# Performance work log

Measured on AMD Instinct MI355X. Metric: run time of the kernel, lower is better.

The kernel has to match this reference:

```python
"""Hybrid decoder block: parallel gated differential-attention and gated-linear-attention branches.

Inputs: x (BATCH, SEQ, D_MODEL) float32 plus learned parameters (per-layer tensors stacked on a
leading DEPTH axis). Sixteen learned meta tokens are prepended (positions 0..15), the layer stack
runs over SEQ+16 positions causally, a final RMSNorm is applied and the meta positions are dropped.
Output: (BATCH, SEQ, D_MODEL).
"""
import math
import jax, jax.numpy as jnp
from jax import lax
import numpy as np

D_MODEL = 1024
BATCH = 4
SEQ = 4096
DEPTH = 1

N_META = 16
ROPE_THETA = 500000.0
NORM_EPS = 1e-5

DA_HEADS = 8
DA_HEAD_DIM = 64
DA_V_DIM = 2 * DA_HEAD_DIM
DA_QK_WIDTH = DA_HEADS * 2 * DA_HEAD_DIM
DA_WIDTH = DA_HEADS * DA_V_DIM
DA_ROT_DIM = DA_HEAD_DIM // 4
Q_BLOCK = 128

GLA_HEADS = 4
GLA_KEY_DIM = D_MODEL // 2
GLA_VAL_DIM = D_MODEL
GLA_DK = GLA_KEY_DIM // GLA_HEADS
GLA_DV = GLA_VAL_DIM // GLA_HEADS
GLA_GATE_RANK = 16
GLA_GATE_NORMALIZER = 16.0
GLA_CHUNK = 64

IN_SPLITS = (DA_QK_WIDTH, DA_QK_WIDTH, DA_WIDTH, DA_WIDTH,
             GLA_KEY_DIM, GLA_KEY_DIM, GLA_VAL_DIM, GLA_VAL_DIM,
             GLA_GATE_RANK,
             D_MODEL, D_MODEL)
W_IN_COLS = 4 * 1024 + 512 + 512 + 1024 + 1024 + 16 + 2 * 1024


def rms_norm(x, w, eps=NORM_EPS):
    xf = x.astype(jnp.float32)
    y = xf * lax.rsqrt(jnp.mean(xf * xf, axis=-1, keepdims=True) + eps)
    return (y * w.astype(jnp.float32)).astype(x.dtype)


def partial_rope(x, pos):
    half = DA_ROT_DIM // 2
    inv_freq = ROPE_THETA ** (-jnp.arange(half, dtype=jnp.float32) / half)
    ang = pos.astype(jnp.float32)[:, None] * inv_freq[None, :]
    cos, sin = jnp.cos(ang), jnp.sin(ang)
    xr = x[..., :DA_ROT_DIM].astype(jnp.float32)
    x1, x2 = xr[..., :half], xr[..., half:]
    rot = jnp.concatenate([x1 * cos - x2 * sin, x2 * cos + x1 * sin], axis=-1).astype(x.dtype)
    return jnp.concatenate([rot, x[..., DA_ROT_DIM:]], axis=-1)


def diff_attn_block(q1, q2, q_pos, k1, k2, v, k_pos, lam):
    scale = DA_HEAD_DIM ** -0.5
    mask = k_pos[None, :] <= q_pos[:, None]

    def probs(q, k):
        s = jnp.einsum("bhqd,bhkd->bhqk", q, k).astype(jnp.float32) * scale
        return jax.nn.softmax(jnp.where(mask, s, -jnp.inf), axis=-1)

    p = probs(q1, k1) - lam * probs(q2, k2)
    return jnp.einsum("bhqk,bhkv->bhqv", p.astype(v.dtype), v)


def diff_attention(q1, q2, k1, k2, v, pos, lam):
    B, H, L, d = q1.shape
    S = L - N_META
    nb = S // Q_BLOCK
    o_meta = diff_attn_block(q1[:, :, :N_META], q2[:, :, :N_META], pos[:N_META],
                             k1[:, :, :N_META], k2[:, :, :N_META], v[:, :, :N_META],
                             pos[:N_META], lam)

    def blocks(t):
        return t[:, :, N_META:].reshape(B, H, nb, Q_BLOCK, t.shape[-1]).transpose(2, 0, 1, 3, 4)

    pos_b = pos[N_META:].reshape(nb, Q_BLOCK)
    o_real = lax.map(lambda a: diff_attn_block(a[0], a[1], a[2], k1, k2, v, pos, lam),
                     (blocks(q1), blocks(q2), pos_b))
    o_real = o_real.transpose(1, 2, 0, 3, 4).reshape(B, H, S, v.shape[-1])
    return jnp.concatenate([o_meta, o_real], axis=2)


def gla_chunk(state, q, k, v, lg):
    f32 = jnp.float32
    C = q.shape[2]
    qf = q.astype(f32) * (GLA_DK ** -0.5)
    kf, vf = k.astype(f32), v.astype(f32)
    b = jnp.cumsum(lg.astype(f32), axis=2)
    causal = jnp.tril(jnp.ones((C, C), dtype=bool))[None, None, :, :, None]
    decay = jnp.exp(jnp.where(causal, b[:, :, :, None, :] - b[:, :, None, :, :], -jnp.inf))
    a = jnp.einsum("bhtc,bhjc,bhtjc->bhtj", qf, kf, decay)
    o = (jnp.einsum("bhtj,bhjv->bhtv", a, vf)
         + jnp.einsum("bhtc,bhcv->bhtv", qf * jnp.exp(b), state))
    b_last = b[:, :, -1]
    new_state = (jnp.exp(b_last)[..., None] * state
                 + jnp.einsum("bhjc,bhjv->bhcv", kf * jnp.exp(b_last[:, :, None, :] - b), vf))
    return new_state, o.astype(v.dtype)


def gla(q, k, v, lg):
    B, H, L, _ = q.shape
    S = L - N_META
    nc = S // GLA_CHUNK
    s0 = jnp.zeros((B, H, GLA_DK, GLA_DV), jnp.float32)
    s1, o_meta = gla_chunk(s0, q[:, :, :N_META], k[:, :, :N_META], v[:, :, :N_META], lg[:, :, :N_META])

    def chunks(t):
        return t[:, :, N_META:].reshape(B, H, nc, GLA_CHUNK, t.shape[-1]).transpose(2, 0, 1, 3, 4)

    _, o_real = lax.scan(lambda st, xs: gla_chunk(st, *xs), s1,
                         (chunks(q), chunks(k), chunks(v), chunks(lg)))
    o_real = o_real.transpose(1, 2, 0, 3, 4).reshape(B, H, S, GLA_DV)
    return jnp.concatenate([o_meta, o_real], axis=2)


def hybrid_layer(h, pos, lam_init, norm_w, w_in, lam_q1, lam_k1, lam_q2, lam_k2, da_subln_w,
                 gla_gate_w2, gla_gate_b, gla_norm_w, w_branch_a, w_branch_b, w_out):
    B, L, _ = h.shape
    u = rms_norm(h, norm_w)
    proj = u @ w_in
    (a_q, a_k, a_v, a_z, g_q, g_k, g_v, g_z, g_lr, gate_a, gate_b) = jnp.split(
        proj, list(np.cumsum(IN_SPLITS)[:-1]), axis=-1)

    qa = a_q.reshape(B, L, DA_HEADS, 2, DA_HEAD_DIM).transpose(3, 0, 2, 1, 4)
    ka = a_k.reshape(B, L, DA_HEADS, 2, DA_HEAD_DIM).transpose(3, 0, 2, 1, 4)
    va = a_v.reshape(B, L, DA_HEADS, DA_V_DIM).transpose(0, 2, 1, 3)
    q1, q2 = partial_rope(qa[0], pos), partial_rope(qa[1], pos)
    k1, k2 = partial_rope(ka[0], pos), partial_rope(ka[1], pos)
    lam = (jnp.exp(jnp.sum(lam_q1.astype(jnp.float32) * lam_k1.astype(jnp.float32)))
           - jnp.exp(jnp.sum(lam_q2.astype(jnp.float32) * lam_k2.astype(jnp.float32)))
           + lam_init)
    o_a = diff_attention(q1, q2, k1, k2, va, pos, lam)
    o_a = rms_norm(o_a, da_subln_w) * (1.0 - lam_init)
    o_a = o_a.transpose(0, 2, 1, 3).reshape(B, L, DA_WIDTH) * jax.nn.silu(a_z)
    y_a = o_a @ w_branch_a

    qb = g_q.reshape(B, L, GLA_HEADS, GLA_DK).transpose(0, 2, 1, 3)
    kb = g_k.reshape(B, L, GLA_HEADS, GLA_DK).transpose(0, 2, 1, 3)
    vb = g_v.reshape(B, L, GLA_HEADS, GLA_DV).transpose(0, 2, 1, 3)
    gk = (g_lr @ gla_gate_w2 + gla_gate_b).astype(jnp.float32)
    lg = (jax.nn.log_sigmoid(gk) / GLA_GATE_NORMALIZER).reshape(B, L, GLA_HEADS, GLA_DK).transpose(0, 2, 1, 3)
    o_b = rms_norm(gla(qb, kb, vb, lg), gla_norm_w)
    o_b = o_b.transpose(0, 2, 1, 3).reshape(B, L, GLA_VAL_DIM) * jax.nn.silu(g_z)
    y_b = o_b @ w_branch_b

    merged = jax.nn.sigmoid(gate_a) * y_a + jax.nn.sigmoid(gate_b) * y_b
    return h + merged @ w_out


def setup_inputs(seed: int = 0) -> dict:
    key = jax.random.key(seed)
    ks = jax.random.split(key, 17)
    f32 = jnp.float32
    n = lambda k, shape, s: jax.random.normal(k, shape, f32) * s
    return {
        "x": n(ks[0], (BATCH, SEQ, D_MODEL), 1.0),
        "meta_tokens": n(ks[1], (N_META, D_MODEL), 1.0),
        "norm_w": 1.0 + n(ks[2], (DEPTH, D_MODEL), 0.02),
        "w_in": n(ks[3], (DEPTH, D_MODEL, W_IN_COLS), D_MODEL ** -0.5),
        "lam_q1": n(ks[4], (DEPTH, DA_HEAD_DIM), 0.1),
        "lam_k1": n(ks[5], (DEPTH, DA_HEAD_DIM), 0.1),
        "lam_q2": n(ks[6], (DEPTH, DA_HEAD_DIM), 0.1),
        "lam_k2": n(ks[7], (DEPTH, DA_HEAD_DIM), 0.1),
        "da_subln_w": 1.0 + n(ks[8], (DEPTH, DA_V_DIM), 0.02),
        "gla_gate_w2": n(ks[9], (DEPTH, GLA_GATE_RANK, GLA_KEY_DIM), GLA_GATE_RANK ** -0.5),
        "gla_gate_b": n(ks[10], (DEPTH, GLA_KEY_DIM), 0.01),
        "gla_norm_w": 1.0 + n(ks[11], (DEPTH, GLA_DV), 0.02),
        "w_branch_a": n(ks[12], (DEPTH, DA_WIDTH, D_MODEL), DA_WIDTH ** -0.5),
        "w_branch_b": n(ks[13], (DEPTH, GLA_VAL_DIM, D_MODEL), GLA_VAL_DIM ** -0.5),
        "w_out": n(ks[14], (DEPTH, D_MODEL, D_MODEL), D_MODEL ** -0.5),
        "final_norm_w": 1.0 + n(ks[15], (D_MODEL,), 0.02),
    }


def reference(x, meta_tokens, norm_w, w_in, lam_q1, lam_k1, lam_q2, lam_k2, da_subln_w,
              gla_gate_w2, gla_gate_b, gla_norm_w, w_branch_a, w_branch_b, w_out, final_norm_w):
    B, S, D = x.shape
    meta = jnp.broadcast_to(meta_tokens.astype(x.dtype)[None], (B, N_META, D))
    h = jnp.concatenate([meta, x], axis=1)
    pos = jnp.arange(N_META + S, dtype=jnp.int32)
    for layer in range(DEPTH):
        lam_init = 0.8 - 0.6 * math.exp(-0.3 * layer)
        h = hybrid_layer(h, pos, lam_init, norm_w[layer], w_in[layer], lam_q1[layer], lam_k1[layer],
                         lam_q2[layer], lam_k2[layer], da_subln_w[layer], gla_gate_w2[layer],
                         gla_gate_b[layer], gla_norm_w[layer], w_branch_a[layer], w_branch_b[layer],
                         w_out[layer])
    return rms_norm(h, final_norm_w)[:, N_META:]
```

## Files before the change

kernel.hip:

```cpp
#include <hip/hip_runtime.h>
#include <hip/hip_cooperative_groups.h>
#include <cstdio>
#include <cstdint>
namespace cg = cooperative_groups;

#ifndef MULTI_LAUNCH
#define MULTI_LAUNCH 0
#endif
#ifndef PROBE_REP
#define PROBE_REP 0
#endif

typedef unsigned short bf16_t;
typedef short bf16x8 __attribute__((ext_vector_type(8)));
typedef float f32x4 __attribute__((ext_vector_type(4)));
typedef float f32x2 __attribute__((ext_vector_type(2)));
typedef float f32x16 __attribute__((ext_vector_type(16)));
typedef unsigned u32x4 __attribute__((ext_vector_type(4)));
typedef unsigned u32x2 __attribute__((ext_vector_type(2)));
typedef __bf16 bfv2 __attribute__((ext_vector_type(2)));

#define DI __device__ __forceinline__
#define MFMA32(a, b, c) __builtin_amdgcn_mfma_f32_32x32x16_bf16((a), (b), (c), 0, 0, 0)
#define MFMA16(a, b, c) __builtin_amdgcn_mfma_f32_16x16x32_bf16((a), (b), (c), 0, 0, 0)

DI unsigned pk2(float a, float b) { f32x2 v = {a, b}; return __builtin_bit_cast(unsigned, __builtin_convertvector(v, bfv2)); }
DI float bf2f(bf16_t v) { return __uint_as_float(((unsigned)v) << 16); }
DI float bflo(unsigned u) { return __uint_as_float(u << 16); }
DI float bfhi(unsigned u) { return __uint_as_float(u & 0xffff0000u); }
DI bf16_t f2bf(float a) { return (bf16_t)(pk2(a, 0.f) & 0xffffu); }
DI float wave_sum(float v) {
#pragma unroll
    for (int o = 32; o; o >>= 1) v += __shfl_xor(v, o);
    return v;
}
DI int opaque_tid() { int t = threadIdx.x; asm volatile("" : "+v"(t)); return t; }
DI float sigmoidf_(float z) { return 1.f / (1.f + __expf(-z)); }
DI float siluf_(float z) { return z / (1.f + __expf(-z)); }

constexpr int D = 1024, NB = 4, SEQ = 4096, MROWS = NB * SEQ;
constexpr int NIN = 9232, NINP = 9344;
constexpr float EPS = 1e-5f;

constexpr size_t SZ_ACT = (size_t)MROWS * 1024 * 2;
constexpr size_t OFF_WIN_T = 0;
constexpr size_t OFF_WA_T = OFF_WIN_T + (size_t)NINP * 1024 * 2;
constexpr size_t OFF_WB_T = OFF_WA_T + 2097152;
constexpr size_t OFF_WO_T = OFF_WB_T + 2097152;
constexpr size_t OFF_AK = OFF_WO_T + 2097152;
constexpr size_t OFF_AVT = OFF_AK + SZ_ACT;
constexpr size_t OFF_AZ = OFF_AVT + SZ_ACT;
constexpr size_t OFF_GVT = OFF_AZ + SZ_ACT;
constexpr size_t OFF_GZ = OFF_GVT + SZ_ACT;
constexpr size_t OFF_GA = OFF_GZ + SZ_ACT;
constexpr size_t OFF_GB = OFF_GA + SZ_ACT;
constexpr size_t OFF_GLR = OFF_GB + SZ_ACT;
constexpr size_t OFF_RSTD = OFF_GLR + (size_t)MROWS * 16 * 2;
constexpr size_t OFF_ROPE = OFF_RSTD + 65792;
constexpr size_t OFF_AKM = OFF_ROPE + 263168;
constexpr size_t OFF_AVTM = OFF_AKM + 131072;
constexpr size_t OFF_GVTM = OFF_AVTM + 131072;
constexpr size_t OFF_GKM = OFF_GVTM + 131072;
constexpr size_t OFF_GLRM = OFF_GKM + 16384;
constexpr size_t OFF_KTM = OFF_GLRM + 512;
constexpr size_t OFF_KTTM = OFF_KTM + 65536;
constexpr size_t OFF_DEC = OFF_KTTM + 65536;
constexpr size_t OFF_DECM = OFF_DEC + 524288;
constexpr size_t OFF_SSQB = OFF_DECM + 2048;
constexpr size_t OFF_SSQH = OFF_SSQB + 4194304;
constexpr size_t OFF_CTR = OFF_SSQH + 1048576;
constexpr size_t OFF_XBM = OFF_CTR + 256;
constexpr size_t OFF_XBAR = OFF_XBM + 32768;
constexpr size_t WS_END = OFF_XBAR + 16384;
constexpr size_t OFF_XB = OFF_GA;
constexpr size_t OFF_SGA = OFF_GB;
constexpr size_t OFF_SGB = OFF_GB + (size_t)MROWS * 1024;
static_assert(WS_END <= 268435456ull, "workspace over 256 MiB");
constexpr size_t DO_AQ = 0, DO_GQ = SZ_ACT, DO_GK = SZ_ACT + SZ_ACT / 2;

constexpr int G_ROWB = 144;
constexpr int G_SW = 128 * G_ROWB, G_SX = 256 * G_ROWB, G_STAGE = G_SW + G_SX;
constexpr int G_SW4 = 256 * G_ROWB, G_STAGE4 = G_SW4 + G_SX;
constexpr int LDS_SCALE = 2 * G_STAGE4;
constexpr int LDS_ITEM = LDS_SCALE + 4096;
constexpr int LDS_BYTES = LDS_ITEM + 64;

struct Params {
    const float *x, *meta, *norm_w, *w_in, *lq1, *lk1, *lq2, *lk2, *subln_w, *gate_w2, *gate_b, *gla_norm_w, *wa, *wb, *wo, *final_w;
    float* out;
    unsigned char* ws;
    int phase_lo, phase_hi;
};

template <int MODE>
DI void p0_transpose_item(const Params& p, int item, float* tile) {
    const int tid = opaque_tid();
    const float* W = MODE == 0 ? p.w_in : MODE == 1 ? p.wa : MODE == 2 ? p.wb : p.wo;
    const int ldw = MODE == 0 ? NIN : 1024;
    const int nbc = MODE == 0 ? NINP / 64 : 16;
    bf16_t* WT = (bf16_t*)(p.ws + (MODE == 0 ? OFF_WIN_T : MODE == 1 ? OFF_WA_T : MODE == 2 ? OFF_WB_T : OFF_WO_T));
    const int kb = item / nbc, nb = item % nbc, k0 = kb * 64, n0 = nb * 64;
#pragma unroll
    for (int i = 0; i < 8; ++i) {
        const int kk = (tid >> 6) + 8 * i, nn = tid & 63, n = n0 + nn, k = k0 + kk;
        int src = n;
        if (MODE == 0) { src = n < 7168 ? n : (n < 9216 ? n + 16 : (n < 9232 ? n - 2048 : -1)); }
        float sc = 1.f;
        if (MODE == 0) sc = p.norm_w[k];
        if (MODE == 1) sc = 0.8f * p.subln_w[k & 127];
        if (MODE == 2) sc = p.gla_norm_w[k & 255];
        float v = 0.f;
        if (src >= 0) v = W[(size_t)k * ldw + src] * sc;
        tile[kk * 65 + nn] = v;
    }
    __syncthreads();
    {
        const int nn = tid >> 3, c = tid & 7;
        const float* s = tile + (8 * c) * 65 + nn;
        u32x4 o;
        o.x = pk2(s[0 * 65], s[1 * 65]); o.y = pk2(s[2 * 65], s[3 * 65]); o.z = pk2(s[4 * 65], s[5 * 65]); o.w = pk2(s[6 * 65], s[7 * 65]);
        *(u32x4*)(WT + (size_t)(n0 + nn) * 1024 + k0 + 8 * c) = o;
    }
    __syncthreads();
}

DI void phase0(const Params& p, unsigned char* lds) {
    const int tid = opaque_tid(), lane = tid & 63, wave = tid >> 6;
    float* tile = (float*)lds;
    constexpr int I_WIN = 16 * (NINP / 64), I_SQ = 256;
    constexpr int I_T = I_WIN + 3 * I_SQ;
    constexpr int I_RSTD = (MROWS + 16 + 7) / 8;
    constexpr int I_ROPE = (4112 * 8 + 511) / 512;
    constexpr int I_ZERO = 393216 / 8192;
    constexpr int I_ALL = I_T + I_RSTD + I_ROPE + I_ZERO;
    for (int it = blockIdx.x; it < I_ALL; it += gridDim.x) {
        int r = it;
        if (r < I_WIN) { p0_transpose_item<0>(p, r, tile); continue; } r -= I_WIN;
        if (r < I_SQ) { p0_transpose_item<1>(p, r, tile); continue; } r -= I_SQ;
        if (r < I_SQ) { p0_transpose_item<2>(p, r, tile); continue; } r -= I_SQ;
        if (r < I_SQ) { p0_transpose_item<3>(p, r, tile); continue; } r -= I_SQ;
        if (r < I_RSTD) {
            const int row = r * 8 + wave;
            if (row < MROWS + 16) {
                const float* src = row < MROWS ? p.x + (size_t)row * 1024 : p.meta + (size_t)(row - MROWS) * 1024;
                const f32x4* xr = (const f32x4*)src + lane;
                float s = 0.f;
#pragma unroll
                for (int j = 0; j < 4; ++j) { const f32x4 v = xr[64 * j]; s += (v.x * v.x + v.y * v.y) + (v.z * v.z + v.w * v.w); }
                s = wave_sum(s);
                if (lane == 0) ((float*)(p.ws + OFF_RSTD))[row] = 1.0f / sqrtf(s * (1.0f / 1024.0f) + EPS);
                bf16_t* xbrow = row < MROWS ? (bf16_t*)(p.ws + OFF_XB) + (size_t)row * 1024 : (bf16_t*)(p.ws + OFF_XBM) + (size_t)(row - MROWS) * 1024;
#pragma unroll
                for (int j = 0; j < 4; ++j) { const f32x4 v = xr[64 * j]; u32x2 o; o.x = pk2(v.x, v.y); o.y = pk2(v.z, v.w); *(u32x2*)(xbrow + 256 * j + 4 * lane) = o; }
            }
            continue;
        }
        r -= I_RSTD;
        if (r < I_ROPE) {
            const int e = r * 512 + tid;
            if (e < 4112 * 8) {
                const int pos = e >> 3, i = e & 7;
                const float inv = powf(500000.0f, -(float)i / 8.0f);
                const float ang = (float)pos * inv;
                float* t = (float*)(p.ws + OFF_ROPE) + (size_t)e * 2;
                t[0] = cosf(ang); t[1] = sinf(ang);
            }
            continue;
        }
        r -= I_ROPE;
        { u32x4 z = {0u, 0u, 0u, 0u}; *(u32x4*)(p.ws + OFF_AKM + (size_t)r * 8192 + tid * 16) = z; }
    }
}

template <int NI, bool HS>
DI void gemm_tile(f32x16 (&acc)[NI][2], const bf16_t* __restrict__ Wt, const bf16_t* __restrict__ X, unsigned char* lds, const float (&hs)[2][3]) {
    const int tid = opaque_tid(), lane = tid & 63, wave = tid >> 6, l31 = lane & 31, h = lane >> 5;
    const int wn = wave & 1, wm = wave >> 1;
    constexpr int SW = NI * 64 * G_ROWB, STAGE = SW + G_SX;
    u32x4 wreg[NI];
    u32x4 xreg[4];
    const int prow = tid >> 3, pc = tid & 7;
    const bf16_t* wp = Wt + (size_t)prow * 1024 + pc * 8;
    const bf16_t* xp = X + (size_t)prow * 1024 + pc * 8;
#define G_LOAD(kt_)                                                                                                  \
    {                                                                                                                \
        _Pragma("unroll") for (int i = 0; i < NI; ++i) wreg[i] = *(const u32x4*)(wp + (size_t)i * 64 * 1024 + (kt_) * 64); \
        _Pragma("unroll") for (int i = 0; i < 4; ++i) xreg[i] = *(const u32x4*)(xp + (size_t)i * 64 * 1024 + (kt_) * 64);  \
    }
#define G_STORE(buf_)                                                                                                \
    {                                                                                                                \
        unsigned char* sW_ = lds + (buf_) * STAGE + prow * G_ROWB + pc * 16; unsigned char* sX_ = sW_ + SW;          \
        _Pragma("unroll") for (int i = 0; i < NI; ++i) *(u32x4*)(sW_ + i * 64 * G_ROWB) = wreg[i];                   \
        _Pragma("unroll") for (int i = 0; i < 4; ++i) *(u32x4*)(sX_ + i * 64 * G_ROWB) = xreg[i];                    \
    }
    G_LOAD(0);
    G_STORE(0);
    __syncthreads();
    for (int kt = 0; kt < 16; ++kt) {
        if (kt + 1 < 16) G_LOAD(kt + 1);
        if (HS) {
            if (kt == 4 || kt == 8 || kt == 12) {
                const float s0 = kt == 4 ? hs[0][0] : (kt == 8 ? hs[0][1] : hs[0][2]);
                const float s1 = kt == 4 ? hs[1][0] : (kt == 8 ? hs[1][1] : hs[1][2]);
#pragma unroll
                for (int n = 0; n < NI; ++n)
#pragma unroll
                    for (int i = 0; i < 16; ++i) { acc[n][0][i] *= s0; acc[n][1][i] *= s1; }
            }
        }
        {
            const unsigned char* sW = lds + (kt & 1) * STAGE + (wn * NI * 32 + l31) * G_ROWB + h * 16;
            const unsigned char* sX = lds + (kt & 1) * STAGE + SW + (wm * 64 + l31) * G_ROWB + h * 16;
#pragma unroll
            for (int ks = 0; ks < 4; ++ks) {
                const bf16x8 x0 = *(const bf16x8*)(sX + ks * 32), x1 = *(const bf16x8*)(sX + 32 * G_ROWB + ks * 32);
#pragma unroll
                for (int n = 0; n < NI; ++n) {
                    const bf16x8 w = *(const bf16x8*)(sW + n * 32 * G_ROWB + ks * 32);
                    acc[n][0] = MFMA32(w, x0, acc[n][0]); acc[n][1] = MFMA32(w, x1, acc[n][1]);
                }
            }
        }
        if (kt + 1 < 16) G_STORE((kt + 1) & 1);
        __syncthreads();
    }
#undef G_LOAD
#undef G_STORE
}

template <int NI>
DI void zero_acc(f32x16 (&acc)[NI][2]) {
#pragma unroll
    for (int a = 0; a < NI; ++a)
#pragma unroll
        for (int b = 0; b < 2; ++b)
#pragma unroll
            for (int i = 0; i < 16; ++i) acc[a][b][i] = 0.f;
}

namespace pg8 {
#define PG8_LAS __attribute__((address_space(3)))
typedef unsigned short bf16_t;
typedef short bf16x8 __attribute__((ext_vector_type(8)));
typedef float f32x4 __attribute__((ext_vector_type(4)));
typedef unsigned u32x4 __attribute__((ext_vector_type(4)));
constexpr int BM = 256, BK = 64, HALF = 128, HTB = HALF * BK * 2  , STAGE_BYTES = 8 * HTB, NXCD = 8, WGM = 8;

__host__ __device__ __forceinline__ int lds_byte(int r, int c) { const int st = (r >> 4) * 2 + (c >> 5), rr = r & 15, cc = c & 31, ob = rr * 64 + cc * 2; return st * 1024 + (ob ^ (((ob >> 9) & 1) << 5)); }
__host__ __device__ __forceinline__ void stage_rc(int b, int& R, int& C) { const int st = b / 1024, sb = b % 1024, swz = sb ^ (((sb >> 9) & 1) << 5); R = (st >> 1) * 16 + swz / 64; C = (st & 1) * 32 + (swz % 64) / 2; }
__host__ __device__ __forceinline__ int perm32(int rho) { const int n = rho >> 4, i = rho & 15; return 8 * (i >> 2) + 4 * n + (i & 3); }

struct Unit { int pm, pn; };
struct Gemm { const bf16_t* A; const bf16_t* Bt; int M, N, K; };

template <class Epi, class Sched, bool ALIGN_EPI = false, bool SP2 = false>
__device__ __forceinline__ void gemm_phase(PG8_LAS unsigned char* lds, const Gemm g, const Sched& S, const Epi& E) {
    const int tid = opaque_tid(), wid = __builtin_amdgcn_readfirstlane(tid >> 6), lane = tid & 63, wr = wid >> 2, wc = wid & 3, fr = lane & 15, fq = lane >> 4;
    const int K = g.K, nt = K / BK;
    unsigned voffA[2], voffB[2];
#pragma unroll
    for (int i = 0; i < 2; ++i) { int R, C; stage_rc(tid * 16 + i * 8192, R, C); const int Rb = Epi::PERM ? ((R & ~31) + perm32(R & 31)) : R;
        voffA[i] = (unsigned)(R * K + C) * 2u; voffB[i] = (unsigned)(Rb * K + C) * 2u; }
    const size_t kstep = (size_t)(BK * 2);
    const size_t hstep = (size_t)HALF * K * 2;
    const size_t tstep = 2 * hstep;
    const unsigned ldsw = (unsigned)wid * 1024u;
    const int aoff = lds_byte(wr * 64 + fr, fq * 8), boff = lds_byte(wc * 32 + fr, fq * 8);
#define PG8_SA(b, h) (((b) * 2 + (h)) * HTB)
#define PG8_SB(b, h) ((4 + (b) * 2 + (h)) * HTB)
#define PG8_STAGE(bufoff, gbase, voff) do { _Pragma("unroll") for (int _i = 0; _i < 2; ++_i) \
        __builtin_amdgcn_global_load_lds((const unsigned*)((const char*)(gbase) + (voff)[_i]), (PG8_LAS unsigned*)(lds + (bufoff) + ldsw + _i * 8192), 16, 0, 0); } while (0)
#define PG8_LDA(dst, b, h) do { _Pragma("unroll") for (int m = 0; m < 4; ++m) _Pragma("unroll") for (int k = 0; k < 2; ++k) dst[m][k] = *(const PG8_LAS bf16x8*)(lds + PG8_SA(b, h) + aoff + m * 2048 + k * 1024); } while (0)
#define PG8_LDB(dst, b, h) do { _Pragma("unroll") for (int n = 0; n < 2; ++n) _Pragma("unroll") for (int k = 0; k < 2; ++k) dst[n][k] = *(const PG8_LAS bf16x8*)(lds + PG8_SB(b, h) + boff + n * 2048 + k * 1024); } while (0)
#define PG8_MMA(ai, bj, At, Bt) do { __builtin_amdgcn_s_setprio(1); _Pragma("unroll") for (int m = 0; m < 4; ++m) _Pragma("unroll") for (int n = 0; n < 2; ++n) _Pragma("unroll") for (int k = 0; k < 2; ++k) \
        acc[ai][bj][m][n] = __builtin_amdgcn_mfma_f32_16x16x32_bf16(Bt[n][k], At[m][k], acc[ai][bj][m][n], 0, 0, 0); __builtin_amdgcn_s_setprio(0); } while (0)
#define PG8_WAIT_V(n) asm volatile("s_waitcnt vmcnt(" #n ")" ::: "memory")
#define PG8_WAIT_L(n) asm volatile("s_waitcnt lgkmcnt(" #n ")" ::: "memory")
#define PG8_BAR __builtin_amdgcn_s_barrier()
#define PG8_SCHED __builtin_amdgcn_sched_barrier(0)
    Unit cur, nxt; int ui = 0;
    if (!S.next(0, cur)) return;
    f32x4 acc[2][2][4][2];
#pragma unroll
    for (int a = 0; a < 2; ++a)
#pragma unroll
        for (int b = 0; b < 2; ++b)
#pragma unroll
            for (int m = 0; m < 4; ++m)
#pragma unroll
                for (int n = 0; n < 2; ++n) acc[a][b][m][n] = (f32x4){0.f, 0.f, 0.f, 0.f};
    bf16x8 At[4][2], B0[2][2], B1[2][2];
    const char* cA = (const char*)g.A + (size_t)cur.pm * tstep; const char* cB = (const char*)g.Bt + (size_t)cur.pn * tstep;
    S.a_ready(cur);
    if constexpr (SP2) {
        PG8_STAGE(PG8_SB(0, 0), cB, voffB); PG8_STAGE(PG8_SB(0, 1), cB + hstep, voffB); PG8_STAGE(PG8_SA(0, 0), cA, voffA); PG8_STAGE(PG8_SA(0, 1), cA + hstep, voffA);
        if (wr == 1) PG8_BAR;
        PG8_WAIT_V(2); PG8_BAR;
        PG8_STAGE(PG8_SB(1, 0), cB + kstep, voffB); PG8_STAGE(PG8_SA(1, 0), cA + kstep, voffA); PG8_STAGE(PG8_SB(1, 1), cB + hstep + kstep, voffB);
        PG8_WAIT_V(6); PG8_BAR;
    } else {
        PG8_STAGE(PG8_SB(0, 0), cB, voffB); PG8_STAGE(PG8_SA(0, 0), cA, voffA); PG8_STAGE(PG8_SB(0, 1), cB + hstep, voffB); PG8_STAGE(PG8_SA(0, 1), cA + hstep, voffA);
        if (wr == 1) PG8_BAR;
        PG8_WAIT_V(4); PG8_BAR;
        PG8_STAGE(PG8_SB(1, 0), cB + kstep, voffB); PG8_STAGE(PG8_SA(1, 0), cA + kstep, voffA); PG8_STAGE(PG8_SB(1, 1), cB + hstep + kstep, voffB);
        PG8_WAIT_V(6); PG8_BAR;
    }
    for (;;) {
        const bool has_next = S.next(ui + 1, nxt);
        const char* nA = has_next ? (const char*)g.A + (size_t)nxt.pm * tstep : cA; const char* nB = has_next ? (const char*)g.Bt + (size_t)nxt.pn * tstep : cB;
        for (int t = 0; t < nt; t += 2) {
            const bool last = (t == nt - 2);
            const char* a1 = cA + (size_t)(t + 1) * kstep;
            const char* a2 = last ? nA : cA + (size_t)(t + 2) * kstep; const char* b2 = last ? nB : cB + (size_t)(t + 2) * kstep;
            const char* a3 = a2 + kstep; const char* b3 = b2 + kstep;
            if (last && has_next) S.a_ready(nxt);
            if constexpr (SP2) {
            PG8_LDB(B0, 0, 0); PG8_LDB(B1, 0, 1); PG8_SCHED; PG8_LDA(At, 0, 0); PG8_STAGE(PG8_SA(1, 1), a1 + hstep, voffA);
            PG8_WAIT_V(8); PG8_WAIT_L(0); PG8_BAR; PG8_MMA(0, 0, At, B0); PG8_MMA(0, 1, At, B1); PG8_BAR; PG8_SCHED;
            PG8_LDA(At, 0, 1); PG8_STAGE(PG8_SB(0, 0), b2, voffB); PG8_STAGE(PG8_SB(0, 1), b2 + hstep, voffB); PG8_STAGE(PG8_SA(0, 0), a2, voffA);
            PG8_WAIT_V(8); PG8_WAIT_L(0); PG8_BAR; PG8_MMA(1, 0, At, B0); PG8_MMA(1, 1, At, B1); PG8_BAR; PG8_SCHED;
            PG8_LDB(B0, 1, 0); PG8_LDB(B1, 1, 1); PG8_SCHED; PG8_LDA(At, 1, 0); PG8_STAGE(PG8_SA(0, 1), a2 + hstep, voffA);
            PG8_WAIT_V(8); PG8_WAIT_L(0); PG8_BAR; PG8_MMA(0, 0, At, B0); PG8_MMA(0, 1, At, B1); PG8_BAR; PG8_SCHED;
            PG8_LDA(At, 1, 1); PG8_STAGE(PG8_SB(1, 0), b3, voffB); PG8_STAGE(PG8_SB(1, 1), b3 + hstep, voffB); PG8_STAGE(PG8_SA(1, 0), a3, voffA);
            PG8_WAIT_V(8); PG8_WAIT_L(0); PG8_BAR; PG8_MMA(1, 0, At, B0); PG8_MMA(1, 1, At, B1); PG8_BAR; PG8_SCHED;
            } else {
            PG8_LDB(B0, 0, 0); PG8_SCHED; PG8_LDA(At, 0, 0); PG8_STAGE(PG8_SA(1, 1), a1 + hstep, voffA);
            PG8_WAIT_L(8); PG8_BAR; PG8_WAIT_L(0); PG8_MMA(0, 0, At, B0); PG8_BAR; PG8_SCHED;
            PG8_LDB(B1, 0, 1); PG8_STAGE(PG8_SB(0, 0), b2, voffB);
            PG8_BAR; PG8_WAIT_L(0); PG8_MMA(0, 1, At, B1); PG8_BAR;
            PG8_LDA(At, 0, 1); PG8_STAGE(PG8_SA(0, 0), a2, voffA);
            PG8_BAR; PG8_WAIT_L(0); PG8_MMA(1, 0, At, B0); PG8_BAR; PG8_SCHED;
            PG8_STAGE(PG8_SB(0, 1), b2 + hstep, voffB);
            PG8_WAIT_V(6); PG8_BAR; PG8_MMA(1, 1, At, B1); PG8_BAR;
            PG8_LDB(B0, 1, 0); PG8_SCHED; PG8_LDA(At, 1, 0); PG8_STAGE(PG8_SA(0, 1), a2 + hstep, voffA);
            PG8_WAIT_L(8); PG8_BAR; PG8_WAIT_L(0); PG8_MMA(0, 0, At, B0); PG8_BAR; PG8_SCHED;
            PG8_LDB(B1, 1, 1); PG8_STAGE(PG8_SB(1, 0), b3, voffB);
            PG8_BAR; PG8_WAIT_L(0); PG8_MMA(0, 1, At, B1); PG8_BAR;
            PG8_LDA(At, 1, 1); PG8_STAGE(PG8_SA(1, 0), a3, voffA);
            PG8_BAR; PG8_WAIT_L(0); PG8_MMA(1, 0, At, B0); PG8_BAR; PG8_SCHED;
            PG8_STAGE(PG8_SB(1, 1), b3 + hstep, voffB);
            PG8_WAIT_V(6); PG8_BAR; PG8_MMA(1, 1, At, B1); PG8_BAR;
            }
        }
        if constexpr (ALIGN_EPI) { if (wr == 0) PG8_BAR; }
        if constexpr (!Epi::AFTER_DRAIN) { E(acc, cur, wr, wc, fr, fq); S.done(cur); }
        if (!has_next) break;
#pragma unroll
        for (int a = 0; a < 2; ++a)
#pragma unroll
            for (int b = 0; b < 2; ++b)
#pragma unroll
                for (int m = 0; m < 4; ++m)
#pragma unroll
                    for (int n = 0; n < 2; ++n) acc[a][b][m][n] = (f32x4){0.f, 0.f, 0.f, 0.f};
        cur = nxt; cA = nA; cB = nB; ++ui;
        if constexpr (ALIGN_EPI) { if (wr == 1) PG8_BAR; }
    }
    PG8_WAIT_V(0);
    if constexpr (!ALIGN_EPI) { if (wr == 0) PG8_BAR; }
    PG8_BAR;
    if constexpr (Epi::AFTER_DRAIN) { E.fused(acc, cur, wr, wc, fr, fq, lds, wid, lane); S.done(cur); }
#undef PG8_SA
#undef PG8_SB
#undef PG8_STAGE
#undef PG8_LDA
#undef PG8_LDB
#undef PG8_MMA
#undef PG8_WAIT_V
#undef PG8_WAIT_L
#undef PG8_BAR
#undef PG8_SCHED
}
}

DI unsigned sig_u8(float z) { return (unsigned)(255.0f / (1.0f + __expf(-z)) + 0.5f); }
struct SchedP1 {
    DI bool next(int i, pg8::Unit& u) const {
        constexpr int NT = 36;
        const int id = (int)blockIdx.x + i * (int)gridDim.x;
        if (id >= 64 * NT) return false;
        const int g = id / (16 * NT), rem = id % (16 * NT), reg = rem >> 8, w = rem & 255, x = w & 7, j = w >> 3;
        int mt = g * 16 + 4 * (x & 3) + (j & 3), nt = reg * 16 + 8 * (x >> 2) + (j >> 2);
        if (reg == 2) { const int e = rem - 512; nt = 32 + (e >> 4); mt = g * 16 + (e & 15); }
        u.pm = mt; u.pn = nt; return true;
    }
    DI void a_ready(const pg8::Unit&) const {}
    DI void done(const pg8::Unit&) const {}
};
struct SchedSq {
    DI bool next(int i, pg8::Unit& u) const {
        const int id = (int)blockIdx.x + i * (int)gridDim.x;
        if (id >= 256) return false;
        u.pm = 8 * (id & 7) + ((id >> 3) & 7); u.pn = id >> 6; return true;
    }
    DI void a_ready(const pg8::Unit&) const {}
    DI void done(const pg8::Unit&) const {}
};
struct EpiInProj {
    static constexpr bool PERM = false, AFTER_DRAIN = false;
    unsigned char* ws; unsigned char* dout;
    DI void operator()(const pg8::f32x4 (&acc)[2][2][4][2], const pg8::Unit& u, int wr, int wc, int fr, int fq) const {
        const int nt = u.pn;
        int split, nc0;
        if (nt < 4) { split = 0; nc0 = nt * 256; }
        else if (nt < 8) { split = 1; nc0 = (nt - 4) * 256; }
        else if (nt < 12) { split = 2; nc0 = (nt - 8) * 256; }
        else if (nt < 16) { split = 3; nc0 = (nt - 12) * 256; }
        else if (nt < 18) { split = 4; nc0 = (nt - 16) * 256; }
        else if (nt < 20) { split = 5; nc0 = (nt - 18) * 256; }
        else if (nt < 24) { split = 6; nc0 = (nt - 20) * 256; }
        else if (nt < 28) { split = 7; nc0 = (nt - 24) * 256; }
        else if (nt < 32) { split = 9; nc0 = (nt - 28) * 256; }
        else { split = 10; nc0 = (nt - 32) * 256; }
        const float* rstd = (const float*)(ws + OFF_RSTD);
        const float* rope = (const float*)(ws + OFF_ROPE);
        const bool do_rope = split <= 1 && (wc & 1) == 0;
#pragma unroll
        for (int ai = 0; ai < 2; ++ai)
#pragma unroll
            for (int m = 0; m < 4; ++m) {
                const int tok = u.pm * 256 + ai * 128 + wr * 64 + m * 16 + fr;
                const float rs = rstd[tok];
                const int pos = 16 + (tok & 4095), b = tok >> 12, s = tok & 4095;
#pragma unroll
                for (int bj = 0; bj < 2; ++bj)
#pragma unroll
                    for (int n = 0; n < 2; ++n) {
                        const int nb = nc0 + bj * 128 + wc * 32 + n * 16 + 4 * fq;
                        float v[4];
#pragma unroll
                        for (int j = 0; j < 4; ++j) v[j] = acc[ai][bj][m][n][j] * rs;
                        if (n == 0 && do_rope) {
                            const float* cs = rope + ((size_t)pos * 8 + 4 * (fq & 1)) * 2;
#pragma unroll
                            for (int j = 0; j < 4; ++j) {
                                const float other = __shfl_xor(v[j], 32);
                                const float c = cs[2 * j], sn = cs[2 * j + 1];
                                v[j] = fq < 2 ? (v[j] * c - other * sn) : (v[j] * c + other * sn);
                            }
                        }
                        if (split == 2 || split == 6) {
                            const int hshift = split == 2 ? 7 : 8, nheads = split == 2 ? 8 : 4, dvn = 1 << hshift;
                            bf16_t* base = (bf16_t*)(ws + (split == 2 ? OFF_AVT : OFF_GVT));
#pragma unroll
                            for (int j = 0; j < 4; ++j) {
                                const int nn = nb + j, hd = nn >> hshift, dv = nn & (dvn - 1);
                                base[((size_t)(b * nheads + hd) * dvn + dv) * 4096 + s] = f2bf(v[j]);
                            }
                        } else if (split >= 9) {
                            const unsigned o = sig_u8(v[0]) | (sig_u8(v[1]) << 8) | (sig_u8(v[2]) << 16) | (sig_u8(v[3]) << 24);
                            *(unsigned*)(ws + (split == 9 ? OFF_SGA : OFF_SGB) + (size_t)tok * 1024 + nb) = o;
                        } else {
                            bf16_t* dst; int ld;
                            switch (split) {
                                case 0: dst = (bf16_t*)(dout + DO_AQ); ld = 1024; break;
                                case 1: dst = (bf16_t*)(ws + OFF_AK); ld = 1024; break;
                                case 3: dst = (bf16_t*)(ws + OFF_AZ); ld = 1024; break;
                                case 4: dst = (bf16_t*)(dout + DO_GQ); ld = 512; break;
                                case 5: dst = (bf16_t*)(dout + DO_GK); ld = 512; break;
                                default: dst = (bf16_t*)(ws + OFF_GZ); ld = 1024; break;
                            }
                            u32x2 o; o.x = pk2(v[0], v[1]); o.y = pk2(v[2], v[3]);
                            *(u32x2*)(dst + (size_t)tok * ld + nb) = o;
                        }
                    }
            }
    }
};

DI void p1_glr_job(const Params& p, unsigned char* lds, int job) {
    const int tid = opaque_tid(), lane = tid & 63, wave = tid >> 6, l15 = lane & 15, g = lane >> 4;
    const int rtile = wave & 3, khalf = wave >> 2;
    const bf16_t* xb = (const bf16_t*)(p.ws + OFF_XB);
    const bf16_t* wt = (const bf16_t*)(p.ws + OFF_WIN_T) + (size_t)9216 * 1024;
    const size_t row0 = (size_t)job * 64 + rtile * 16;
    const bf16_t* ap = xb + (row0 + l15) * 1024 + khalf * 512 + 8 * g;
    const bf16_t* bp = wt + (size_t)l15 * 1024 + khalf * 512 + 8 * g;
    f32x4 acc = (f32x4){0.f, 0.f, 0.f, 0.f};
#pragma unroll 4
    for (int ks = 0; ks < 16; ++ks) {
        const bf16x8 a = *(const bf16x8*)(ap + ks * 32), bb = *(const bf16x8*)(bp + ks * 32);
        acc = MFMA16(a, bb, acc);
    }
    f32x4* red = (f32x4*)lds;
    __syncthreads();
    if (khalf == 1) red[rtile * 64 + lane] = acc;
    __syncthreads();
    if (khalf == 0) {
        const f32x4 o = red[rtile * 64 + lane];
        const float* rstd = (const float*)(p.ws + OFF_RSTD);
        bf16_t* glr = (bf16_t*)(p.ws + OFF_GLR);
#pragma unroll
        for (int i = 0; i < 4; ++i) {
            const size_t row = row0 + 4 * g + i;
            glr[row * 16 + l15] = f2bf((acc[i] + o[i]) * rstd[row]);
        }
    }
    __syncthreads();
}

DI void p1_meta_job(const Params& p, unsigned char* lds, int job) {
    const int tid = opaque_tid(), lane = tid & 63, wave = tid >> 6, l15 = lane & 15, g = lane >> 4;
    int c0;
    if (job < 64) c0 = 1024 + job * 16;
    else if (job < 128) c0 = 2048 + (job - 64) * 16;
    else if (job < 160) c0 = 4608 + (job - 128) * 16;
    else if (job < 224) c0 = 5120 + (job - 160) * 16;
    else c0 = 9216;
    const bf16_t* xbm = (const bf16_t*)(p.ws + OFF_XBM);
    const bf16_t* wt = (const bf16_t*)(p.ws + OFF_WIN_T);
    const bf16_t* ap = xbm + (size_t)l15 * 1024 + wave * 128 + 8 * g;
    const bf16_t* bp = wt + (size_t)(c0 + l15) * 1024 + wave * 128 + 8 * g;
    f32x4 acc = (f32x4){0.f, 0.f, 0.f, 0.f};
#pragma unroll
    for (int ks = 0; ks < 4; ++ks) {
        const bf16x8 a = *(const bf16x8*)(ap + ks * 32), bb = *(const bf16x8*)(bp + ks * 32);
        acc = MFMA16(a, bb, acc);
    }
    f32x4* red = (f32x4*)lds;
    __syncthreads();
    red[wave * 64 + lane] = acc;
    __syncthreads();
    if (wave == 0) {
        f32x4 s = red[lane];
#pragma unroll
        for (int w = 1; w < 8; ++w) { const f32x4 t = red[w * 64 + lane]; s.x += t.x; s.y += t.y; s.z += t.z; s.w += t.w; }
        const float* rstd = (const float*)(p.ws + OFF_RSTD) + MROWS;
        const float* rope = (const float*)(p.ws + OFF_ROPE);
        unsigned char* ws = p.ws;
        const int col = c0 + l15;
#pragma unroll
        for (int i = 0; i < 4; ++i) {
            const int row = 4 * g + i;
            float v = s[i] * rstd[row];
            if (job < 64 && (c0 & 63) == 0) {
                const float other = __shfl_xor(v, 8);
                const float* cs = rope + ((size_t)row * 8 + (l15 & 7)) * 2;
                const float c = cs[0], sn = cs[1];
                v = (l15 < 8) ? (v * c - other * sn) : (v * c + other * sn);
            }
            const bf16_t val = f2bf(v);
            if (job < 64) ((bf16_t*)(ws + OFF_AKM))[(size_t)(48 + row) * 1024 + (col - 1024)] = val;
            else if (job < 128) { const int n = col - 2048; ((bf16_t*)(ws + OFF_AVTM))[(size_t)n * 64 + 48 + row] = val; }
            else if (job < 160) ((bf16_t*)(ws + OFF_GKM))[(size_t)row * 512 + (col - 4608)] = val;
            else if (job < 224) { const int n = col - 5120; ((bf16_t*)(ws + OFF_GVTM))[(size_t)n * 64 + 48 + row] = val; }
            else ((bf16_t*)(ws + OFF_GLRM))[row * 16 + l15] = val;
        }
    }
    __syncthreads();
}

DI void phase1(const Params& p, unsigned char* lds) {
    for (int j = blockIdx.x; j < 256; j += gridDim.x) p1_glr_job(p, lds, j);
    for (int j = blockIdx.x; j < 225; j += gridDim.x) p1_meta_job(p, lds, j);
    pg8::Gemm g; g.A = (const bf16_t*)(p.ws + OFF_XB); g.Bt = (const bf16_t*)(p.ws + OFF_WIN_T); g.M = MROWS; g.N = 9216; g.K = 1024;
    SchedP1 S; EpiInProj E; E.ws = p.ws; E.dout = (unsigned char*)p.out;
    pg8::gemm_phase<EpiInProj, SchedP1, true, true>((PG8_LAS unsigned char*)lds, g, S, E);
}

DI void phase15(const Params& p, unsigned char* lds) {
    const int tid = opaque_tid(), col = tid;
    float w2[16];
#pragma unroll
    for (int j = 0; j < 16; ++j) w2[j] = p.gate_w2[j * 512 + col];
    const float bias = p.gate_b[col];
    unsigned char* ws = p.ws;
    unsigned char* dout = (unsigned char*)p.out;
    for (int item = blockIdx.x; item < 257; item += gridDim.x) {
        const bool meta = item == 256;
        const int b = item >> 6, c = item & 63;
        const size_t row0 = (size_t)b * 4096 + c * 64;
        const bf16_t* glr = meta ? (const bf16_t*)(ws + OFF_GLRM) : (const bf16_t*)(ws + OFF_GLR) + row0 * 16;
        const int nrows = meta ? 16 : 64;
        bf16_t* qp = (bf16_t*)(dout + DO_GQ) + row0 * 512 + col;
        const bf16_t* kin = meta ? (const bf16_t*)(ws + OFF_GKM) + col : (const bf16_t*)(dout + DO_GK) + row0 * 512 + col;
        bf16_t* kout = meta ? (bf16_t*)(ws + OFF_KTM) + 48 * 512 + col : (bf16_t*)(dout + DO_GK) + row0 * 512 + col;
        bf16_t* ktt = meta ? (bf16_t*)(ws + OFF_KTTM) + (size_t)col * 64 + 48 : (bf16_t*)(ws + OFF_WIN_T) + ((size_t)b * 512 + col) * 4096 + c * 64;
        __syncthreads();
        if (tid < nrows * 2) ((u32x4*)lds)[tid] = ((const u32x4*)glr)[tid];
        __syncthreads();
        float bsum = 0.f;
        bf16_t kc[8], qc[8], kn[8], qn[8];
#pragma unroll
        for (int rr = 0; rr < 8; ++rr) { kc[rr] = kin[(size_t)rr * 512]; qc[rr] = meta ? (bf16_t)0 : qp[(size_t)rr * 512]; }
        for (int r0 = 0; r0 < nrows; r0 += 8) {
            if (r0 + 8 < nrows) {
#pragma unroll
                for (int rr = 0; rr < 8; ++rr) { kn[rr] = kin[(size_t)(r0 + 8 + rr) * 512]; qn[rr] = meta ? (bf16_t)0 : qp[(size_t)(r0 + 8 + rr) * 512]; }
            }
            float kt8[8];
#pragma unroll
            for (int rr = 0; rr < 8; ++rr) {
                const int r = r0 + rr;
                const u32x4* g4 = (const u32x4*)(lds + r * 32);
                const u32x4 ga = g4[0], gb = g4[1];
                float gk = bias;
                gk += bflo(ga.x) * w2[0] + bfhi(ga.x) * w2[1] + bflo(ga.y) * w2[2] + bfhi(ga.y) * w2[3];
                gk += bflo(ga.z) * w2[4] + bfhi(ga.z) * w2[5] + bflo(ga.w) * w2[6] + bfhi(ga.w) * w2[7];
                gk += bflo(gb.x) * w2[8] + bfhi(gb.x) * w2[9] + bflo(gb.y) * w2[10] + bfhi(gb.y) * w2[11];
                gk += bflo(gb.z) * w2[12] + bfhi(gb.z) * w2[13] + bflo(gb.w) * w2[14] + bfhi(gb.w) * w2[15];
                const float lg = (fminf(gk, 0.f) - __logf(1.0f + __expf(-fabsf(gk)))) * (1.0f / 16.0f);
                bsum += lg;
                const float eb = __expf(bsum);
                const float kt = bf2f(kc[rr]) * __builtin_amdgcn_rcpf(eb);
                kt8[rr] = kt;
                kout[(size_t)r * 512] = f2bf(kt);
                if (!meta) qp[(size_t)r * 512] = f2bf(bf2f(qc[rr]) * 0.08838834764831845f * eb);
            }
            u32x4 o; o.x = pk2(kt8[0], kt8[1]); o.y = pk2(kt8[2], kt8[3]); o.z = pk2(kt8[4], kt8[5]); o.w = pk2(kt8[6], kt8[7]);
            *(u32x4*)(ktt + r0) = o;
#pragma unroll
            for (int rr = 0; rr < 8; ++rr) { kc[rr] = kn[rr]; qc[rr] = qn[rr]; }
        }
        if (meta) {
            ((float*)(ws + OFF_DECM))[col] = expf(bsum);
            bf16_t* km = (bf16_t*)(ws + OFF_KTM);
            for (int r = 0; r < 48; ++r) km[r * 512 + col] = 0;
            u32x4 z = {0u, 0u, 0u, 0u};
            u32x4* kz = (u32x4*)((bf16_t*)(ws + OFF_KTTM) + (size_t)col * 64);
#pragma unroll
            for (int j = 0; j < 6; ++j) kz[j] = z;
        } else {
            ((float*)(ws + OFF_DEC))[((size_t)b * 64 + c) * 512 + col] = expf(bsum);
        }
    }
}

constexpr int A_KROWB = 272, A_VROWB = 144, A_KB = 64 * A_KROWB, A_VB = 128 * A_VROWB, A_STAGE = A_KB + A_VB;
DI void attn_s(const unsigned char* sK, int tt, int qb, int qs, int sub, int l31, int h,
               const bf16x8 (&qf)[4], f32x16 (&O)[4], float& m, float& l, bf16x8 (&pb)[4]) {
    const float SC = 0.125f * 1.4426950408889634f;
    f32x16 st[2];
#pragma unroll
    for (int k2 = 0; k2 < 2; ++k2)
#pragma unroll
        for (int i = 0; i < 16; ++i) st[k2][i] = 0.f;
    {
        const unsigned char* kb = sK + l31 * A_KROWB + (sub * 64 + 8 * h) * 2;
        bf16x8 ka[4], kc[4];
#pragma unroll
        for (int i = 0; i < 4; ++i) ka[i] = *(const bf16x8*)(kb + (i & 1) * 32 * A_KROWB + (i >> 1) * 32);
        __builtin_amdgcn_sched_barrier(0);
#pragma unroll
        for (int i = 0; i < 4; ++i) kc[i] = *(const bf16x8*)(kb + (i & 1) * 32 * A_KROWB + (2 + (i >> 1)) * 32);
        __builtin_amdgcn_sched_barrier(0);
#pragma unroll
        for (int i = 0; i < 4; ++i) st[i & 1] = MFMA32(ka[i], qf[i >> 1], st[i & 1]);
        __builtin_amdgcn_sched_barrier(0);
#pragma unroll
        for (int i = 0; i < 4; ++i) st[i & 1] = MFMA32(kc[i], qf[2 + (i >> 1)], st[i & 1]);
    }
    if (tt == 0) {
#pragma unroll
        for (int i = 0; i < 16; ++i) { st[0][i] = -INFINITY; if (i < 8) st[1][i] = -INFINITY; }
    } else if (tt >= 2 * qb + 1) {
        const int kbase = (tt - 1) * 64 + 4 * h;
#pragma unroll
        for (int k2 = 0; k2 < 2; ++k2)
#pragma unroll
            for (int i = 0; i < 16; ++i) {
                const int key = kbase + k2 * 32 + (i & 3) + 8 * (i >> 2);
                if (key > qs) st[k2][i] = -INFINITY;
            }
    }
    f32x16 mv;
#pragma unroll
    for (int i = 0; i < 16; ++i) mv[i] = fmaxf(st[0][i], st[1][i]);
    float mx = fmaxf(fmaxf(fmaxf(fmaxf(mv[0], mv[1]), mv[2]), fmaxf(fmaxf(mv[3], mv[4]), mv[5])), fmaxf(fmaxf(mv[6], mv[7]), mv[8]));
    mx = fmaxf(mx, fmaxf(fmaxf(fmaxf(mv[9], mv[10]), mv[11]), fmaxf(fmaxf(mv[12], mv[13]), mv[14])));
    mx = fmaxf(mx, mv[15]);
    mx = fmaxf(mx, __shfl_xor(mx, 32));
    const float mcand = fmaxf(m, mx);
    if (__builtin_amdgcn_ballot_w64((mcand - m) * SC > 8.0f) != 0ull) {
        const float alpha = __builtin_amdgcn_exp2f((m - mcand) * SC);
        m = mcand;
        l *= alpha;
#pragma unroll
        for (int d = 0; d < 4; ++d) O[d] = O[d] * alpha;
    }
    const float mc = m * SC;
#pragma unroll
    for (int k2 = 0; k2 < 2; ++k2) {
        st[k2] = st[k2] * SC - mc;
#pragma unroll
        for (int i = 0; i < 16; ++i) st[k2][i] = __builtin_amdgcn_exp2f(st[k2][i]);
    }
    {
        const f32x16 sv = st[0] + st[1];
        const float ps = (((sv[0] + sv[1]) + (sv[2] + sv[3])) + ((sv[4] + sv[5]) + (sv[6] + sv[7]))) + (((sv[8] + sv[9]) + (sv[10] + sv[11])) + ((sv[12] + sv[13]) + (sv[14] + sv[15])));
        l += ps;
    }
#pragma unroll
    for (int k4 = 0; k4 < 4; ++k4) {
        const int k2 = k4 >> 1, o8 = 8 * (k4 & 1);
        u32x4 pk;
        pk.x = pk2(st[k2][o8 + 0], st[k2][o8 + 1]); pk.y = pk2(st[k2][o8 + 2], st[k2][o8 + 3]);
        pk.z = pk2(st[k2][o8 + 4], st[k2][o8 + 5]); pk.w = pk2(st[k2][o8 + 6], st[k2][o8 + 7]);
        pb[k4] = __builtin_bit_cast(bf16x8, pk);
    }
}
DI void attn_pv(const unsigned char* sV, int l31, int h, const bf16x8 (&pb)[4], f32x16 (&O)[4]) {
    {
        const unsigned char* vb = sV + l31 * A_VROWB + 16 * h;
        bf16x8 va[4], vc[4];
#pragma unroll
        for (int d = 0; d < 4; ++d) va[d] = *(const bf16x8*)(vb + d * 32 * A_VROWB);
        __builtin_amdgcn_sched_barrier(0);
#pragma unroll
        for (int d = 0; d < 4; ++d) vc[d] = *(const bf16x8*)(vb + d * 32 * A_VROWB + 32);
        __builtin_amdgcn_sched_barrier(0);
#pragma unroll
        for (int d = 0; d < 4; ++d) O[d] = MFMA32(va[d], pb[0], O[d]);
        __builtin_amdgcn_sched_barrier(0);
#pragma unroll
        for (int d = 0; d < 4; ++d) va[d] = *(const bf16x8*)(vb + d * 32 * A_VROWB + 64);
        __builtin_amdgcn_sched_barrier(0);
#pragma unroll
        for (int d = 0; d < 4; ++d) O[d] = MFMA32(vc[d], pb[1], O[d]);
        __builtin_amdgcn_sched_barrier(0);
#pragma unroll
        for (int d = 0; d < 4; ++d) vc[d] = *(const bf16x8*)(vb + d * 32 * A_VROWB + 96);
        __builtin_amdgcn_sched_barrier(0);
#pragma unroll
        for (int d = 0; d < 4; ++d) O[d] = MFMA32(va[d], pb[2], O[d]);
        __builtin_amdgcn_sched_barrier(0);
#pragma unroll
        for (int d = 0; d < 4; ++d) O[d] = MFMA32(vc[d], pb[3], O[d]);
    }
}

DI void attn_item(const Params& p, unsigned char* lds, int b, int hd, int qb) {
    const int tid = opaque_tid(), lane = tid & 63, wave = tid >> 6, l31 = lane & 31, h = lane >> 5;
    const int sub = wave >> 2, rt = wave & 3;
    const bf16_t* aq = (const bf16_t*)((unsigned char*)p.out + DO_AQ);
    const bf16_t* ak = (const bf16_t*)(p.ws + OFF_AK);
    const bf16_t* avT = (const bf16_t*)(p.ws + OFF_AVT);
    const bf16_t* akm = (const bf16_t*)(p.ws + OFF_AKM);
    const bf16_t* avTm = (const bf16_t*)(p.ws + OFF_AVTM);
    bf16_t* az = (bf16_t*)(p.ws + OFF_AZ);
    const int qs = qb * 128 + rt * 32 + l31;
    const size_t grow = (size_t)b * 4096 + qs;
    bf16x8 qf[4];
#pragma unroll
    for (int ks = 0; ks < 4; ++ks) qf[ks] = *(const bf16x8*)(aq + grow * 1024 + hd * 128 + sub * 64 + ks * 16 + 8 * h);
    f32x16 O[4];
#pragma unroll
    for (int d = 0; d < 4; ++d)
#pragma unroll
        for (int i = 0; i < 16; ++i) O[d][i] = 0.f;
    float m = -INFINITY, l = 0.f;
    const int T = 2 * qb + 3;
    u32x4 k0r[2], v0r[2];
    const int krow_ = tid >> 4, kc_ = tid & 15, vdv_ = tid >> 3, vc_ = tid & 7;
    const bf16_t* kp = ak + ((size_t)b * 4096 + krow_) * 1024 + hd * 128 + kc_ * 8;
    const bf16_t* vp_ = avT + ((size_t)(b * 8 + hd) * 128 + vdv_) * 4096 + vc_ * 8;
#define A_LOAD_REAL(KR, VR)                                                                                                   \
    {                                                                                                                         \
        KR[0] = *(const u32x4*)kp; KR[1] = *(const u32x4*)(kp + 32 * 1024); kp += 64 * 1024;                                  \
        VR[0] = *(const u32x4*)vp_; VR[1] = *(const u32x4*)(vp_ + (size_t)64 * 4096); vp_ += 64;                              \
    }
#define A_STORE(KR, VR, buf_)                                                                                                 \
    {                                                                                                                         \
        unsigned char* sK_ = lds + (buf_) * A_STAGE; unsigned char* sV_ = sK_ + A_KB;                                         \
        _Pragma("unroll") for (int i = 0; i < 2; ++i) { const int pi = tid + 512 * i, row = pi >> 4, c = pi & 15;              \
            *(u32x4*)(sK_ + row * A_KROWB + c * 16) = KR[i]; }                                                                \
        _Pragma("unroll") for (int i = 0; i < 2; ++i) { const int pi = tid + 512 * i, dv = pi >> 3, c = pi & 7;                \
            unsigned char* d_ = sV_ + dv * A_VROWB + (c >> 1) * 32 + 8 * (c & 1); u32x2 a_, b_; a_.x = VR[i].x; a_.y = VR[i].y; b_.x = VR[i].z; b_.y = VR[i].w; \
            *(u32x2*)d_ = a_; *(u32x2*)(d_ + 16) = b_; }                                                                      \
    }
    {
        const bf16_t* km_ = akm + (size_t)krow_ * 1024 + hd * 128 + kc_ * 8;
        k0r[0] = *(const u32x4*)km_; k0r[1] = *(const u32x4*)(km_ + 32 * 1024);
        const bf16_t* vm_ = avTm + (size_t)(hd * 128 + vdv_) * 64 + vc_ * 8;
        v0r[0] = *(const u32x4*)vm_; v0r[1] = *(const u32x4*)(vm_ + 64 * 64);
    }
    A_STORE(k0r, v0r, 0);
    __syncthreads();
    bf16x8 pb[4];
    int bc = 0, bp = 2, bn = 1;
    for (int tt = 0; tt < T; ++tt) {
        if (tt + 1 < T) A_LOAD_REAL(k0r, v0r);
        if (sub == 0) {
            attn_s(lds + bc * A_STAGE, tt, qb, qs, sub, l31, h, qf, O, m, l, pb);
            attn_pv(lds + bc * A_STAGE + A_KB, l31, h, pb, O);
        } else {
            if (tt > 0) attn_pv(lds + bp * A_STAGE + A_KB, l31, h, pb, O);
            attn_s(lds + bc * A_STAGE, tt, qb, qs, sub, l31, h, qf, O, m, l, pb);
        }
        if (tt + 1 < T) A_STORE(k0r, v0r, bn);
        __syncthreads();
        bp = bc; bc = bn; bn = (bn == 2) ? 0 : bn + 1;
    }
    if (sub == 1) attn_pv(lds + bp * A_STAGE + A_KB, l31, h, pb, O);
    __syncthreads();
#undef A_LOAD_REAL
#undef A_STORE
    float lam;
    {
        const float a_ = wave_sum(p.lq1[lane] * p.lk1[lane]);
        const float b_ = wave_sum(p.lq2[lane] * p.lk2[lane]);
        lam = expf(a_) - expf(b_) + 0.2f;
    }
    const float ltot = l + __shfl_xor(l, 32);
    const float linv = 1.0f / ltot;
    float* ex = (float*)lds;
    if (sub == 1) {
#pragma unroll
        for (int d = 0; d < 4; ++d)
#pragma unroll
            for (int i = 0; i < 16; ++i) { ex[(rt * 32 + l31) * 129 + d * 32 + (i & 3) + 8 * (i >> 2) + 4 * h] = O[d][i] * linv; if (i == 15) __builtin_amdgcn_sched_barrier(0); }
    }
    __syncthreads();
    if (sub == 0) {
        float ss = 0.f;
#pragma unroll
        for (int d = 0; d < 4; ++d)
#pragma unroll
            for (int i = 0; i < 16; ++i) {
                const float o2 = ex[(rt * 32 + l31) * 129 + d * 32 + (i & 3) + 8 * (i >> 2) + 4 * h];
                const float o = O[d][i] * linv - lam * o2;
                O[d][i] = o; ss += o * o;
                if (i == 15) __builtin_amdgcn_sched_barrier(0);
            }
        ss += __shfl_xor(ss, 32);
        const float rstd = 1.0f / sqrtf(ss * (1.0f / 128.0f) + EPS);
#pragma unroll
        for (int d = 0; d < 4; ++d)
#pragma unroll
            for (int g = 0; g < 4; ++g) {
                bf16_t* zp = az + grow * 1024 + hd * 128 + d * 32 + 8 * g + 4 * h;
                const u32x2 zz = *(const u32x2*)zp;
                u32x2 o;
                o.x = pk2(O[d][4 * g] * rstd * siluf_(bflo(zz.x)), O[d][4 * g + 1] * rstd * siluf_(bfhi(zz.x)));
                o.y = pk2(O[d][4 * g + 2] * rstd * siluf_(bflo(zz.y)), O[d][4 * g + 3] * rstd * siluf_(bfhi(zz.y)));
                *(u32x2*)zp = o;
                if (g == 3) __builtin_amdgcn_sched_barrier(0);
            }
    }
    __syncthreads();
}

constexpr int L_KROWB = 272, L_VROWB = 144, L_SROWB = 272;
constexpr int GLA_DL = 4;
#define L_BAR() { asm volatile("s_waitcnt lgkmcnt(0)" ::: "memory"); __builtin_amdgcn_s_barrier(); asm volatile("" ::: "memory"); }
template <int DL>
DI void gla_item(const Params& p, unsigned char* lds, int b, int hh, int sl) {
    constexpr int SLW = 32 * DL, NVP = SLW / 64;
    constexpr int L_K = 0, L_V = 64 * L_KROWB, L_S = L_V + SLW * L_VROWB;
    const int tid = opaque_tid(), lane = tid & 63, wave = tid >> 6, l15 = lane & 15, g = lane >> 4;
    const int tt = wave & 3, dvt = wave >> 2;
    unsigned char* ws = p.ws;
    unsigned char* dout = (unsigned char*)p.out;
    const bf16_t* gq = (const bf16_t*)(dout + DO_GQ);
    const bf16_t* gk = (const bf16_t*)(dout + DO_GK);
    const bf16_t* gvT = (const bf16_t*)(ws + OFF_GVT);
    const bf16_t* ktt = (const bf16_t*)(ws + OFF_WIN_T);
    const float* dec = (const float*)(ws + OFF_DEC);
    bf16_t* gz = (bf16_t*)(ws + OFF_GZ);
    float* ssqb = (float*)(ws + OFF_SSQB);
    unsigned char* sK = lds + L_K; unsigned char* sV = lds + L_V; unsigned char* sS = lds + L_S;
    for (int i = tid; i < SLW * L_SROWB / 4; i += 512) ((unsigned*)sS)[i] = 0u;
    f32x4 sacc[DL][2];
#pragma unroll
    for (int dl = 0; dl < DL; ++dl)
#pragma unroll
        for (int c = 0; c < 2; ++c) sacc[dl][c] = (f32x4){0.f, 0.f, 0.f, 0.f};
    u32x4 nk[2]; u32x4 nv[NVP]; bf16x8 nq[4]; bf16x8 nkt[2][2]; float nd[2]; u32x2 ngz[DL];
    const int cc0 = 16 * (2 * tt) + l15;
    const int dv0 = 16 * (dvt * DL);
    const int krow_ = tid >> 4, kc_ = tid & 15, vdv_ = tid >> 3, vc_ = tid & 7;
    const bf16_t* kp = gk + ((size_t)b * 4096 + krow_) * 512 + hh * 128 + kc_ * 8;
    const bf16_t* vp_ = gvT + ((size_t)(b * 4 + hh) * 256 + sl * SLW + vdv_) * 4096 + vc_ * 8;
    const bf16_t* ktp = ktt + ((size_t)(b * 4 + hh) * 128 + cc0) * 4096 + 8 * g;
    const float* dp = dec + (size_t)b * 64 * 512 + hh * 128 + cc0;
    const bf16_t* qp = gq + ((size_t)b * 4096 + 16 * tt + l15) * 512 + hh * 128 + 8 * g;
    bf16_t* gzp = gz + ((size_t)b * 4096 + 16 * tt + l15) * 1024 + hh * 256 + sl * SLW + dv0 + 4 * g;
#define L_LOAD_META()                                                                                                         \
    {                                                                                                                         \
        const bf16_t* km_ = (const bf16_t*)(ws + OFF_KTM) + (size_t)krow_ * 512 + hh * 128 + kc_ * 8;                         \
        nk[0] = *(const u32x4*)km_; nk[1] = *(const u32x4*)(km_ + 32 * 512);                                                  \
        _Pragma("unroll") for (int i = 0; i < NVP; ++i)                                                                       \
            nv[i] = *(const u32x4*)((const bf16_t*)(ws + OFF_GVTM) + (size_t)(hh * 256 + sl * SLW + vdv_ + 64 * i) * 64 + vc_ * 8); \
        _Pragma("unroll") for (int ct = 0; ct < 2; ++ct) _Pragma("unroll") for (int ks = 0; ks < 2; ++ks)                     \
            nkt[ct][ks] = *(const bf16x8*)((const bf16_t*)(ws + OFF_KTTM) + (size_t)(hh * 128 + cc0 + 16 * ct) * 64 + 32 * ks + 8 * g); \
        _Pragma("unroll") for (int ct = 0; ct < 2; ++ct) nd[ct] = ((const float*)(ws + OFF_DECM))[hh * 128 + cc0 + 16 * ct];  \
        _Pragma("unroll") for (int ks = 0; ks < 4; ++ks) nq[ks] = (bf16x8){0, 0, 0, 0, 0, 0, 0, 0};                           \
        _Pragma("unroll") for (int dl = 0; dl < DL; ++dl) ngz[dl] = (u32x2){0u, 0u};                                          \
    }
#define L_LOAD_REAL()                                                                                                         \
    {                                                                                                                         \
        nk[0] = *(const u32x4*)kp; nk[1] = *(const u32x4*)(kp + 32 * 512); kp += 64 * 512;                                    \
        _Pragma("unroll") for (int i = 0; i < NVP; ++i) nv[i] = *(const u32x4*)(vp_ + (size_t)(64 * i) * 4096);               \
        vp_ += 64;                                                                                                            \
        _Pragma("unroll") for (int ct = 0; ct < 2; ++ct) _Pragma("unroll") for (int ks = 0; ks < 2; ++ks)                     \
            nkt[ct][ks] = *(const bf16x8*)(ktp + (size_t)(16 * ct) * 4096 + 32 * ks);                                         \
        ktp += 64;                                                                                                            \
        nd[0] = dp[0]; nd[1] = dp[16]; dp += 512;                                                                             \
        _Pragma("unroll") for (int ks = 0; ks < 4; ++ks) nq[ks] = *(const bf16x8*)(qp + 32 * ks);                             \
        qp += 64 * 512;                                                                                                       \
        _Pragma("unroll") for (int dl = 0; dl < DL; ++dl) ngz[dl] = *(const u32x2*)(gzp + 16 * dl);                           \
        gzp += 64 * 1024;                                                                                                     \
    }
#define L_STORE()                                                                                                             \
    {                                                                                                                         \
        _Pragma("unroll") for (int i = 0; i < 2; ++i) { const int pi = tid + 512 * i, row = pi >> 4, c = pi & 15;              \
            *(u32x4*)(sK + row * L_KROWB + c * 16) = nk[i]; }                                                                 \
        _Pragma("unroll") for (int i = 0; i < NVP; ++i) *(u32x4*)(sV + (vdv_ + 64 * i) * L_VROWB + vc_ * 16) = nv[i];          \
    }
    L_LOAD_META();
    L_STORE();
    for (int n = 0; n <= 64; ++n) {
        bf16x8 cq[4], ckt[2][2]; float cd[2]; u32x2 cgz[DL];
#pragma unroll
        for (int ks = 0; ks < 4; ++ks) cq[ks] = nq[ks];
#pragma unroll
        for (int ct = 0; ct < 2; ++ct) { cd[ct] = nd[ct]; ckt[ct][0] = nkt[ct][0]; ckt[ct][1] = nkt[ct][1]; }
#pragma unroll
        for (int dl = 0; dl < DL; ++dl) cgz[dl] = ngz[dl];
        L_BAR();
        if (n + 1 <= 64) L_LOAD_REAL();
        if (n > 0) {
            f32x4 at[4];
#pragma unroll
            for (int jt = 0; jt < 4; ++jt) at[jt] = (f32x4){0.f, 0.f, 0.f, 0.f};
            {
                const unsigned char* kb = sK + l15 * L_KROWB + 16 * g;
                bf16x8 ka[8], kc[8];
#pragma unroll
                for (int i = 0; i < 8; ++i) ka[i] = *(const bf16x8*)(kb + (i & 3) * 16 * L_KROWB + (i >> 2) * 64);
                __builtin_amdgcn_sched_barrier(0);
#pragma unroll
                for (int i = 0; i < 8; ++i) kc[i] = *(const bf16x8*)(kb + (i & 3) * 16 * L_KROWB + (2 + (i >> 2)) * 64);
                __builtin_amdgcn_sched_barrier(0);
#pragma unroll
                for (int i = 0; i < 8; ++i) at[i & 3] = MFMA16(ka[i], cq[i >> 2], at[i & 3]);
                __builtin_amdgcn_sched_barrier(0);
#pragma unroll
                for (int i = 0; i < 8; ++i) at[i & 3] = MFMA16(kc[i], cq[2 + (i >> 2)], at[i & 3]);
            }
            const int tl = 16 * tt + l15;
#pragma unroll
            for (int jt = 0; jt < 4; ++jt)
#pragma unroll
                for (int i = 0; i < 4; ++i) if (16 * jt + 4 * g + i > tl) at[jt][i] = 0.f;
            bf16x8 pa[2];
#pragma unroll
            for (int s2 = 0; s2 < 2; ++s2) {
                u32x4 t;
                t.x = pk2(at[2 * s2][0], at[2 * s2][1]); t.y = pk2(at[2 * s2][2], at[2 * s2][3]);
                t.z = pk2(at[2 * s2 + 1][0], at[2 * s2 + 1][1]); t.w = pk2(at[2 * s2 + 1][2], at[2 * s2 + 1][3]);
                pa[s2] = __builtin_bit_cast(bf16x8, t);
            }
            const size_t row = (size_t)b * 4096 + (n - 1) * 64 + 16 * tt + l15;
#pragma unroll
            for (int dl = 0; dl < DL; ++dl) {
                const int dvr = dv0 + 16 * dl + l15;
                f32x4 o = (f32x4){0.f, 0.f, 0.f, 0.f};
                {
                    u32x4 vv[2]; bf16x8 sf[4];
#pragma unroll
                    for (int s2 = 0; s2 < 2; ++s2) {
                        const unsigned char* vp = sV + dvr * L_VROWB + (32 * s2 + 4 * g) * 2;
                        const u32x2 lo = *(const u32x2*)vp, hi = *(const u32x2*)(vp + 32);
                        vv[s2].x = lo.x; vv[s2].y = lo.y; vv[s2].z = hi.x; vv[s2].w = hi.y;
                    }
#pragma unroll
                    for (int ks = 0; ks < 4; ++ks) sf[ks] = *(const bf16x8*)(sS + dvr * L_SROWB + (ks * 32 + 8 * g) * 2);
                    __builtin_amdgcn_sched_barrier(0);
                    f32x4 o2 = (f32x4){0.f, 0.f, 0.f, 0.f};
                    o = MFMA16(__builtin_bit_cast(bf16x8, vv[0]), pa[0], o);
                    o2 = MFMA16(sf[0], cq[0], o2);
                    o = MFMA16(__builtin_bit_cast(bf16x8, vv[1]), pa[1], o);
                    o2 = MFMA16(sf[1], cq[1], o2);
                    o = MFMA16(sf[2], cq[2], o);
                    o2 = MFMA16(sf[3], cq[3], o2);
                    o = o + o2;
                }
                float ss = (o[0] * o[0] + o[1] * o[1]) + (o[2] * o[2] + o[3] * o[3]);
                ss += __shfl_xor(ss, 16); ss += __shfl_xor(ss, 32);
                u32x2 ov;
                ov.x = pk2(o[0] * siluf_(bflo(cgz[dl].x)), o[1] * siluf_(bfhi(cgz[dl].x)));
                ov.y = pk2(o[2] * siluf_(bflo(cgz[dl].y)), o[3] * siluf_(bfhi(cgz[dl].y)));
                *(u32x2*)(gz + row * 1024 + hh * 256 + sl * SLW + dv0 + 16 * dl + 4 * g) = ov;
                if (g == 0) ssqb[(row * 4 + hh) * 16 + sl * 2 * DL + dvt * DL + dl] = ss;
            }
        }
        bf16x8 vfs[DL][2];
#pragma unroll
        for (int dl = 0; dl < DL; ++dl)
#pragma unroll
            for (int ks = 0; ks < 2; ++ks) vfs[dl][ks] = *(const bf16x8*)(sV + (dv0 + 16 * dl + l15) * L_VROWB + (32 * ks + 8 * g) * 2);
        __builtin_amdgcn_sched_barrier(0);
#pragma unroll
        for (int dl = 0; dl < DL; ++dl) {
#pragma unroll
            for (int ks = 0; ks < 2; ++ks) {
                sacc[dl][0] = MFMA16(vfs[dl][ks], ckt[0][ks], sacc[dl][0]);
                sacc[dl][1] = MFMA16(vfs[dl][ks], ckt[1][ks], sacc[dl][1]);
            }
#pragma unroll
            for (int ct = 0; ct < 2; ++ct)
#pragma unroll
                for (int i = 0; i < 4; ++i) sacc[dl][ct][i] *= cd[ct];
        }
        L_BAR();
#pragma unroll
        for (int dl = 0; dl < DL; ++dl)
#pragma unroll
            for (int ct = 0; ct < 2; ++ct)
#pragma unroll
                for (int i = 0; i < 4; ++i)
                    *(bf16_t*)(sS + (dv0 + 16 * dl + 4 * g + i) * L_SROWB + (cc0 + 16 * ct) * 2) = f2bf(sacc[dl][ct][i]);
        if (n + 1 <= 64) L_STORE();
    }
#undef L_LOAD_META
#undef L_LOAD_REAL
#undef L_STORE
    __syncthreads();
}

DI void phase2(const Params& p, unsigned char* lds) {
    const int tid = opaque_tid();
    volatile unsigned* sItem = (volatile unsigned*)(lds + LDS_ITEM);
    constexpr unsigned NSL = 8 / GLA_DL, N_GLA = 2 * NSL, N_ATT = 128;
    if (tid == 0) sItem[1] = 0u;
    for (;;) {
        if (tid == 0) {
            unsigned* heads = (unsigned*)(p.ws + OFF_CTR);
            const unsigned x0 = (unsigned)__builtin_amdgcn_s_getreg((3 << 11) | 20) & 7u;
            unsigned k = sItem[1], it = 0xffffffffu;
            while (k < 8u) {
                const unsigned x = (x0 + k) & 7u;
                const unsigned got = atomicAdd(heads + x, 1u);
                if (got < N_GLA + N_ATT) { it = got | (x << 16); break; }
                ++k;
            }
            sItem[1] = k; sItem[0] = it;
        }
        __syncthreads();
        const unsigned item = (unsigned)__builtin_amdgcn_readfirstlane((int)sItem[0]);
        __syncthreads();
        if (item == 0xffffffffu) break;
        const unsigned x = item >> 16, idx = item & 0xffffu;
        if (idx < N_GLA) { const unsigned gi = x * N_GLA + idx; gla_item<GLA_DL>(p, lds, gi / (4 * NSL), (gi / NSL) & 3, gi % NSL); }
        else { const unsigned a = idx - N_GLA, pair = 4 * x + (a >> 5); attn_item(p, lds, pair & 3, pair >> 2, 31 - (int)(a & 31)); }
    }
}

DI void phase25(const Params& p, unsigned char* lds) {
    const int tid = opaque_tid(), lane = tid & 63, wave = tid >> 6;
    const float* ssqb = (const float*)(p.ws + OFF_SSQB);
    bf16_t* gz = (bf16_t*)(p.ws + OFF_GZ);
    for (int it = blockIdx.x; it < MROWS / 8; it += gridDim.x) {
        const size_t row = (size_t)it * 8 + wave;
        float s = ssqb[(row * 4 + (lane >> 4)) * 16 + (lane & 15)];
        s += __shfl_xor(s, 1); s += __shfl_xor(s, 2); s += __shfl_xor(s, 4); s += __shfl_xor(s, 8);
        const float r = 1.0f / sqrtf(s * (1.0f / 256.0f) + EPS);
        u32x4* ptr = (u32x4*)(gz + row * 1024 + lane * 16);
#pragma unroll
        for (int j = 0; j < 2; ++j) {
            u32x4 u = ptr[j], o;
            o.x = pk2(bflo(u.x) * r, bfhi(u.x) * r); o.y = pk2(bflo(u.y) * r, bfhi(u.y) * r);
            o.z = pk2(bflo(u.z) * r, bfhi(u.z) * r); o.w = pk2(bflo(u.w) * r, bfhi(u.w) * r);
            ptr[j] = o;
        }
    }
}

template <int PASS>
struct EpiMerge {
    static constexpr bool PERM = false, AFTER_DRAIN = false;
    unsigned char* ws;
    DI void operator()(const pg8::f32x4 (&acc)[2][2][4][2], const pg8::Unit& u, int wr, int wc, int fr, int fq) const {
        const unsigned char* sg = ws + (PASS == 0 ? OFF_SGB : OFF_SGA);
        bf16_t* merged = (bf16_t*)(ws + OFF_AK);
#pragma unroll
        for (int ai = 0; ai < 2; ++ai)
#pragma unroll
            for (int m = 0; m < 4; ++m) {
                const size_t tok = (size_t)u.pm * 256 + ai * 128 + wr * 64 + m * 16 + fr;
#pragma unroll
                for (int bj = 0; bj < 2; ++bj)
#pragma unroll
                    for (int n = 0; n < 2; ++n) {
                        const size_t off = tok * 1024 + u.pn * 256 + bj * 128 + wc * 32 + n * 16 + 4 * fq;
                        const unsigned ug = *(const unsigned*)(sg + off);
                        const float q = 1.0f / 255.0f;
                        float m0 = (float)(ug & 255u) * q * acc[ai][bj][m][n][0], m1 = (float)((ug >> 8) & 255u) * q * acc[ai][bj][m][n][1];
                        float m2 = (float)((ug >> 16) & 255u) * q * acc[ai][bj][m][n][2], m3 = (float)(ug >> 24) * q * acc[ai][bj][m][n][3];
                        if (PASS == 1) { const u32x2 t = *(const u32x2*)(merged + off); m0 += bflo(t.x); m1 += bfhi(t.x); m2 += bflo(t.y); m3 += bfhi(t.y); }
                        u32x2 o; o.x = pk2(m0, m1); o.y = pk2(m2, m3);
                        *(u32x2*)(merged + off) = o;
                    }
            }
    }
};
struct EpiOut {
    static constexpr bool PERM = false, AFTER_DRAIN = true;
    unsigned char* ws; const float* x; float* out; const float* fw;
    DI void fused(pg8::f32x4 (&acc)[2][2][4][2], const pg8::Unit& u, int wr, int wc, int fr, int fq, PG8_LAS unsigned char* lds, int wid, int lane) const {
        float* ssqh = (float*)(ws + OFF_SSQH);
        unsigned* pcnt = (unsigned*)(ws + OFF_XBAR + 14336) + u.pm;
#pragma unroll
        for (int ai = 0; ai < 2; ++ai)
#pragma unroll
            for (int m = 0; m < 4; ++m) {
                const size_t tok = (size_t)u.pm * 256 + ai * 128 + wr * 64 + m * 16 + fr;
                float ss = 0.f;
#pragma unroll
                for (int bj = 0; bj < 2; ++bj)
#pragma unroll
                    for (int n = 0; n < 2; ++n) {
                        const size_t off = tok * 1024 + u.pn * 256 + bj * 128 + wc * 32 + n * 16 + 4 * fq;
                        const f32x4 xv = *(const f32x4*)(x + off);
                        f32x4 o = acc[ai][bj][m][n];
                        o.x += xv.x; o.y += xv.y; o.z += xv.z; o.w += xv.w;
                        acc[ai][bj][m][n] = o;
                        ss += (o.x * o.x + o.y * o.y) + (o.z * o.z + o.w * o.w);
                    }
                ss += __shfl_xor(ss, 16); ss += __shfl_xor(ss, 32);
                if (fq == 0) ssqh[tok * 16 + u.pn * 4 + wc] = ss;
            }
        asm volatile("s_waitcnt vmcnt(0)" ::: "memory");
        __syncthreads();
        if (threadIdx.x == 0) {
            __builtin_amdgcn_fence(__ATOMIC_RELEASE, "agent");
            asm volatile("s_waitcnt vmcnt(0)" ::: "memory");
            __hip_atomic_fetch_add(pcnt, 1u, __ATOMIC_RELAXED, __HIP_MEMORY_SCOPE_AGENT);
            unsigned spins = 0u;
            while (__hip_atomic_load(pcnt, __ATOMIC_RELAXED, __HIP_MEMORY_SCOPE_AGENT) < 4u && ++spins < (1u << 22)) __builtin_amdgcn_s_sleep(1);
            __builtin_amdgcn_fence(__ATOMIC_ACQUIRE, "agent");
            asm volatile("s_waitcnt vmcnt(0)" ::: "memory");
        }
        __syncthreads();
#pragma unroll
        for (int ai = 0; ai < 2; ++ai)
#pragma unroll
            for (int m = 0; m < 4; ++m) {
                const size_t tok = (size_t)u.pm * 256 + ai * 128 + wr * 64 + m * 16 + fr;
                const f32x4* sp = (const f32x4*)(ssqh + tok * 16);
                const f32x4 a = sp[0], b2 = sp[1], c = sp[2], d = sp[3];
                const float s = ((a.x + a.y) + (a.z + a.w)) + ((b2.x + b2.y) + (b2.z + b2.w)) + ((c.x + c.y) + (c.z + c.w)) + ((d.x + d.y) + (d.z + d.w));
                const float rstd = 1.0f / sqrtf(s * (1.0f / 1024.0f) + EPS);
#pragma unroll
                for (int bj = 0; bj < 2; ++bj)
#pragma unroll
                    for (int n = 0; n < 2; ++n) {
                        const int col = u.pn * 256 + bj * 128 + wc * 32 + n * 16 + 4 * fq;
                        const f32x4 w = *(const f32x4*)(fw + col);
                        f32x4 o = acc[ai][bj][m][n];
                        o.x = o.x * rstd * w.x; o.y = o.y * rstd * w.y; o.z = o.z * rstd * w.z; o.w = o.w * rstd * w.w;
                        *(f32x4*)(out + tok * 1024 + col) = o;
                    }
            }
    }
};
DI void phase3(const Params& p, unsigned char* lds) {
    SchedSq S;
    {
        pg8::Gemm g; g.A = (const bf16_t*)(p.ws + OFF_GZ); g.Bt = (const bf16_t*)(p.ws + OFF_WB_T); g.M = MROWS; g.N = 1024; g.K = 1024;
        EpiMerge<0> E; E.ws = p.ws;
        pg8::gemm_phase<EpiMerge<0>, SchedSq, true, true>((PG8_LAS unsigned char*)lds, g, S, E);
    }
    {
        pg8::Gemm g; g.A = (const bf16_t*)(p.ws + OFF_AZ); g.Bt = (const bf16_t*)(p.ws + OFF_WA_T); g.M = MROWS; g.N = 1024; g.K = 1024;
        EpiMerge<1> E; E.ws = p.ws;
        pg8::gemm_phase<EpiMerge<1>, SchedSq, true, true>((PG8_LAS unsigned char*)lds, g, S, E);
    }
}
DI void phase4(const Params& p, unsigned char* lds) {
    SchedSq S;
    pg8::Gemm g; g.A = (const bf16_t*)(p.ws + OFF_AK); g.Bt = (const bf16_t*)(p.ws + OFF_WO_T); g.M = MROWS; g.N = 1024; g.K = 1024;
    EpiOut E; E.ws = p.ws; E.x = p.x; E.out = p.out; E.fw = p.final_w;
    pg8::gemm_phase<EpiOut, SchedSq, false, true>((PG8_LAS unsigned char*)lds, g, S, E);
}

DI void phase5(const Params& p, unsigned char* lds) {
    const int tid = opaque_tid(), lane = tid & 63, wave = tid >> 6;
    const float* ssqh = (const float*)(p.ws + OFF_SSQH);
    for (int it = blockIdx.x; it < MROWS / 8; it += gridDim.x) {
        const size_t row = (size_t)it * 8 + wave;
        float s = lane < 16 ? ssqh[row * 16 + lane] : 0.f;
        s = wave_sum(s);
        const float rstd = 1.0f / sqrtf(s * (1.0f / 1024.0f) + EPS);
        f32x4* orow = (f32x4*)(p.out + row * 1024) + lane;
        const f32x4* wrow = (const f32x4*)p.final_w + lane;
#pragma unroll
        for (int j = 0; j < 4; ++j) {
            f32x4 v = orow[64 * j]; const f32x4 w = wrow[64 * j];
            v.x = v.x * rstd * w.x; v.y = v.y * rstd * w.y; v.z = v.z * rstd * w.z; v.w = v.w * rstd * w.w;
            orow[64 * j] = v;
        }
    }
}

#define XB_TMO      128
#define XB_XCNT(j)  (256  + 64 * (j))
#define XB_XSUB(j)  (1280 + 64 * (j))
#define XB_XGEN(j)  (2304 + 64 * (j))
#define XB_TOP      3328
#define XB_TOPGEN   3392
#define XCD_BAR_WORDS 3456
#define XB_SPIN_CAP (1u << 18)
#define LAS __attribute__((address_space(3)))
DI unsigned xb_ld(unsigned* p)              { return __hip_atomic_load(p, __ATOMIC_RELAXED, __HIP_MEMORY_SCOPE_AGENT); }
DI unsigned xb_add(unsigned* p, unsigned v) { return __hip_atomic_fetch_add(p, v, __ATOMIC_RELAXED, __HIP_MEMORY_SCOPE_AGENT); }
DI unsigned xb_xcc_id() { return (unsigned)__builtin_amdgcn_s_getreg((3 << 11) | 20) & 0xFu; }
#define XB_SPIN(cond, bar) do { unsigned _sp = 0; while (cond) { __builtin_amdgcn_s_sleep(1); \
    if ((++_sp & 255u) == 0u) { if (xb_ld(&(bar)[XB_TMO])) break; if (_sp > XB_SPIN_CAP) { atomicAdd(&(bar)[XB_TMO], 1u); break; } } } } while (0)
struct XcdBarrier { unsigned* bar; unsigned x; volatile LAS unsigned* st; };
DI XcdBarrier xcd_barrier_post(unsigned* bar, volatile LAS unsigned* st) {
    XcdBarrier b; b.bar = bar; b.x = xb_xcc_id(); b.st = st;
    if (threadIdx.x == 0) (void)xb_add(&bar[XB_XCNT(b.x)], 1u);
    return b;
}
DI void xcd_barrier_complete(unsigned* bar, unsigned x, unsigned& nloc, unsigned& nx) {
    const unsigned G = gridDim.x * gridDim.y * gridDim.z;
    unsigned sum, cnt, mine, sp = 0u;
    for (;;) {
        sum = 0u; cnt = 0u; mine = 0u;
#pragma unroll
        for (unsigned j = 0; j < 16; ++j) { const unsigned c = xb_ld(&bar[XB_XCNT(j)]); sum += c; cnt += (c > 0u) ? 1u : 0u; mine = (j == x) ? c : mine; }
        if (sum == G) break;
        __builtin_amdgcn_s_sleep(1);
        if ((++sp & 255u) == 0u) { if (xb_ld(&bar[XB_TMO])) break; if (sp > XB_SPIN_CAP) { atomicAdd(&bar[XB_TMO], 1u); break; } }
    }
    nloc = mine > 0u ? mine : 1u; nx = cnt > 0u ? cnt : 1u;
}
DI void xcd_barrier(const XcdBarrier& b) {
    asm volatile("s_waitcnt vmcnt(0)" ::: "memory");
    __syncthreads();
    if (threadIdx.x == 0) {
        unsigned* bar = b.bar;
        __builtin_amdgcn_s_waitcnt(0);
        unsigned nloc = b.st[0], nx = b.st[1];
        if (nloc == 0u) { xcd_barrier_complete(bar, b.x, nloc, nx); b.st[0] = nloc; b.st[1] = nx; }
        const unsigned old = xb_add(&bar[XB_XSUB(b.x)], 1u);
        const unsigned gen = old / nloc;
        if (old + 1u == (gen + 1u) * nloc) {
            __builtin_amdgcn_fence(__ATOMIC_RELEASE, "agent");
            asm volatile("s_waitcnt vmcnt(0)" ::: "memory");
            const unsigned og = xb_add(&bar[XB_TOP], 1u);
            const unsigned tg = og / nx;
            if (og + 1u == (tg + 1u) * nx) xb_add(&bar[XB_TOPGEN], 1u);
            else XB_SPIN(xb_ld(&bar[XB_TOPGEN]) == tg, bar);
            __builtin_amdgcn_fence(__ATOMIC_ACQUIRE, "agent");
            xb_add(&bar[XB_XGEN(b.x)], 1u);
            asm volatile("s_waitcnt vmcnt(0)" ::: "memory");
        } else {
            XB_SPIN(xb_ld(&bar[XB_XGEN(b.x)]) == gen, bar);
            __builtin_amdgcn_fence(__ATOMIC_ACQUIRE, "agent");
            asm volatile("s_waitcnt vmcnt(0)" ::: "memory");
        }
    }
    __syncthreads();
}

DI void run_phase(const Params& p, unsigned char* lds, int ph) {
    switch (ph) {
        case 0: phase0(p, lds); break;
        case 1: phase1(p, lds); break;
        case 2: phase15(p, lds); break;
        case 3: phase2(p, lds); break;
        case 4: phase25(p, lds); phase3(p, lds); break;
        case 5: phase4(p, lds); break;
        default: phase5(p, lds); break;
    }
}

__global__ void __launch_bounds__(512) hybrid_fwd(Params p) {
    extern __shared__ __attribute__((aligned(16))) unsigned char lds[];
#if MULTI_LAUNCH
    run_phase(p, lds, p.phase_lo);
#else
    cg::grid_group grid = cg::this_grid();
    if (p.phase_lo == 77) grid.sync();
    {
        volatile LAS unsigned* st = (volatile LAS unsigned*)(lds + LDS_ITEM + 16);
        if (threadIdx.x == 0) { st[0] = 0u; st[1] = 0u; }
        __syncthreads();
        (void)xcd_barrier_post((unsigned*)(p.ws + OFF_XBAR), st);
    }
#define GRID_BARRIER() { XcdBarrier xb_; xb_.bar = (unsigned*)(p.ws + OFF_XBAR); xb_.x = xb_xcc_id(); xb_.st = (volatile LAS unsigned*)(lds + LDS_ITEM + 16); xcd_barrier(xb_); }
    phase0(p, lds); GRID_BARRIER();
    phase1(p, lds); GRID_BARRIER();
    phase15(p, lds); GRID_BARRIER();
    phase2(p, lds); GRID_BARRIER();
    phase25(p, lds); GRID_BARRIER();
    phase3(p, lds); GRID_BARRIER();
    phase4(p, lds);
#endif
}

extern "C" void kernel_launch(void* const* d_in, const int* in_sizes, int n_in, void* d_out, int out_size, void* d_ws, size_t ws_size, hipStream_t stream) {
    static int grid = 0;
    if (grid == 0) {
        int dev = 0, cus = 0, per_cu = 0;
        hipGetDevice(&dev);
        hipDeviceGetAttribute(&cus, hipDeviceAttributeMultiprocessorCount, dev);
        hipFuncSetAttribute((const void*)hybrid_fwd, hipFuncAttributeMaxDynamicSharedMemorySize, LDS_BYTES);
        hipOccupancyMaxActiveBlocksPerMultiprocessor(&per_cu, (const void*)hybrid_fwd, 512, LDS_BYTES);
        if (per_cu < 1) per_cu = 1;
        if (per_cu > 1) per_cu = 1;
        if (cus <= 0) cus = 256;
        grid = cus * per_cu;
    }
    hipMemsetAsync((unsigned char*)d_ws + OFF_CTR, 0, 256, stream);
    hipMemsetAsync((unsigned char*)d_ws + OFF_XBAR, 0, 16384, stream);
    Params p{};
    p.x = (const float*)d_in[0]; p.meta = (const float*)d_in[1]; p.norm_w = (const float*)d_in[2]; p.w_in = (const float*)d_in[3];
    p.lq1 = (const float*)d_in[4]; p.lk1 = (const float*)d_in[5]; p.lq2 = (const float*)d_in[6]; p.lk2 = (const float*)d_in[7];
    p.subln_w = (const float*)d_in[8]; p.gate_w2 = (const float*)d_in[9]; p.gate_b = (const float*)d_in[10]; p.gla_norm_w = (const float*)d_in[11];
    p.wa = (const float*)d_in[12]; p.wb = (const float*)d_in[13]; p.wo = (const float*)d_in[14]; p.final_w = (const float*)d_in[15];
    p.out = (float*)d_out; p.ws = (unsigned char*)d_ws;
#if MULTI_LAUNCH
    for (int ph = 0; ph < 7; ++ph) {
        p.phase_lo = ph; p.phase_hi = ph + 1;
        hipLaunchKernelGGL(hybrid_fwd, dim3(grid), dim3(512), LDS_BYTES, stream, p);
    }
#else
    p.phase_lo = 0; p.phase_hi = 7;
    void* args[] = {&p};
    hipError_t e = hipLaunchCooperativeKernel((const void*)hybrid_fwd, dim3(grid), dim3(512), args, LDS_BYTES, stream);
    if (e != hipSuccess) fprintf(stderr, "cooperative launch failed: %s (grid %d)\n", hipGetErrorString(e), grid);
#endif
}
```

Before: 1.049 ms.

## Fold GLA group-norm into merge GEMM, widen transposes, fast reciprocals and permlane reductions

Result: faster. 931.7 us (-11.2%).

```diff
diff --git a/kernel.hip b/kernel.hip
--- a/kernel.hip
+++ b/kernel.hip
@@ -35,8 +35,11 @@
     return v;
 }
 DI int opaque_tid() { int t = threadIdx.x; asm volatile("" : "+v"(t)); return t; }
-DI float sigmoidf_(float z) { return 1.f / (1.f + __expf(-z)); }
-DI float siluf_(float z) { return z / (1.f + __expf(-z)); }
+DI float xor32_sum(float x) { auto r = __builtin_amdgcn_permlane32_swap(__float_as_uint(x), __float_as_uint(x), false, false); return __uint_as_float(r[0]) + __uint_as_float(r[1]); }
+DI float xor16_sum(float x) { auto r = __builtin_amdgcn_permlane16_swap(__float_as_uint(x), __float_as_uint(x), false, false); return __uint_as_float(r[0]) + __uint_as_float(r[1]); }
+DI float xor32_max(float x) { auto r = __builtin_amdgcn_permlane32_swap(__float_as_uint(x), __float_as_uint(x), false, false); return fmaxf(__uint_as_float(r[0]), __uint_as_float(r[1])); }
+DI float sigmoidf_(float z) { return __builtin_amdgcn_rcpf(1.f + __expf(-z)); }
+DI float siluf_(float z) { return z * __builtin_amdgcn_rcpf(1.f + __expf(-z)); }
 
 constexpr int D = 1024, NB = 4, SEQ = 4096, MROWS = NB * SEQ;
 constexpr int NIN = 9232, NINP = 9344;
@@ -97,29 +100,36 @@
     const int tid = opaque_tid();
     const float* W = MODE == 0 ? p.w_in : MODE == 1 ? p.wa : MODE == 2 ? p.wb : p.wo;
     const int ldw = MODE == 0 ? NIN : 1024;
-    const int nbc = MODE == 0 ? NINP / 64 : 16;
+    const int nbc = MODE == 0 ? NINP / 128 : 8;
     bf16_t* WT = (bf16_t*)(p.ws + (MODE == 0 ? OFF_WIN_T : MODE == 1 ? OFF_WA_T : MODE == 2 ? OFF_WB_T : OFF_WO_T));
-    const int kb = item / nbc, nb = item % nbc, k0 = kb * 64, n0 = nb * 64;
-#pragma unroll
-    for (int i = 0; i < 8; ++i) {
-        const int kk = (tid >> 6) + 8 * i, nn = tid & 63, n = n0 + nn, k = k0 + kk;
-        int src = n;
-        if (MODE == 0) { src = n < 7168 ? n : (n < 9216 ? n + 16 : (n < 9232 ? n - 2048 : -1)); }
+    const int kb = item / nbc, nb = item % nbc, k0 = kb * 64, n0 = nb * 128;
+    const int nn = tid & 127, n = n0 + nn;
+    int src = n;
+    if (MODE == 0) { src = n < 7168 ? n : (n < 9216 ? n + 16 : (n < 9232 ? n - 2048 : -1)); }
+    float v[16];
+#pragma unroll
+    for (int i = 0; i < 16; ++i) {
+        const int k = k0 + (tid >> 7) + 4 * i;
+        v[i] = src >= 0 ? W[(size_t)k * ldw + src] : 0.f;
+    }
+#pragma unroll
+    for (int i = 0; i < 16; ++i) {
+        const int kk = (tid >> 7) + 4 * i, k = k0 + kk;
         float sc = 1.f;
         if (MODE == 0) sc = p.norm_w[k];
         if (MODE == 1) sc = 0.8f * p.subln_w[k & 127];
         if (MODE == 2) sc = p.gla_norm_w[k & 255];
-        float v = 0.f;
-        if (src >= 0) v = W[(size_t)k * ldw + src] * sc;
-        tile[kk * 65 + nn] = v;
+        tile[kk * 129 + nn] = v[i] * sc;
     }
     __syncthreads();
     {
-        const int nn = tid >> 3, c = tid & 7;
-        const float* s = tile + (8 * c) * 65 + nn;
-        u32x4 o;
-        o.x = pk2(s[0 * 65], s[1 * 65]); o.y = pk2(s[2 * 65], s[3 * 65]); o.z = pk2(s[4 * 65], s[5 * 65]); o.w = pk2(s[6 * 65], s[7 * 65]);
-        *(u32x4*)(WT + (size_t)(n0 + nn) * 1024 + k0 + 8 * c) = o;
+        const int on = tid >> 2, c = tid & 3;
+        const float* s = tile + (16 * c) * 129 + on;
+        u32x4 o0, o1;
+        o0.x = pk2(s[0 * 129], s[1 * 129]); o0.y = pk2(s[2 * 129], s[3 * 129]); o0.z = pk2(s[4 * 129], s[5 * 129]); o0.w = pk2(s[6 * 129], s[7 * 129]);
+        o1.x = pk2(s[8 * 129], s[9 * 129]); o1.y = pk2(s[10 * 129], s[11 * 129]); o1.z = pk2(s[12 * 129], s[13 * 129]); o1.w = pk2(s[14 * 129], s[15 * 129]);
+        u32x4* dst = (u32x4*)(WT + (size_t)(n0 + on) * 1024 + k0 + 16 * c);
+        dst[0] = o0; dst[1] = o1;
     }
     __syncthreads();
 }
@@ -127,9 +137,9 @@
 DI void phase0(const Params& p, unsigned char* lds) {
     const int tid = opaque_tid(), lane = tid & 63, wave = tid >> 6;
     float* tile = (float*)lds;
-    constexpr int I_WIN = 16 * (NINP / 64), I_SQ = 256;
+    constexpr int I_WIN = 16 * (NINP / 128), I_SQ = 128;
     constexpr int I_T = I_WIN + 3 * I_SQ;
-    constexpr int I_RSTD = (MROWS + 16 + 7) / 8;
+    constexpr int I_RSTD = (MROWS + 16 + 15) / 16;
     constexpr int I_ROPE = (4112 * 8 + 511) / 512;
     constexpr int I_ZERO = 393216 / 8192;
     constexpr int I_ALL = I_T + I_RSTD + I_ROPE + I_ZERO;
@@ -140,18 +150,29 @@
         if (r < I_SQ) { p0_transpose_item<2>(p, r, tile); continue; } r -= I_SQ;
         if (r < I_SQ) { p0_transpose_item<3>(p, r, tile); continue; } r -= I_SQ;
         if (r < I_RSTD) {
-            const int row = r * 8 + wave;
-            if (row < MROWS + 16) {
-                const float* src = row < MROWS ? p.x + (size_t)row * 1024 : p.meta + (size_t)(row - MROWS) * 1024;
-                const f32x4* xr = (const f32x4*)src + lane;
+            const int row0 = r * 16 + wave * 2;
+            f32x4 v[2][4];
+#pragma unroll
+            for (int q = 0; q < 2; ++q) {
+                const int row = row0 + q < MROWS + 16 ? row0 + q : MROWS + 15;
+                const float* srcp = row < MROWS ? p.x + (size_t)row * 1024 : p.meta + (size_t)(row - MROWS) * 1024;
+                const f32x4* xr = (const f32x4*)srcp + lane;
+#pragma unroll
+                for (int j = 0; j < 4; ++j) v[q][j] = xr[64 * j];
+            }
+#pragma unroll
+            for (int q = 0; q < 2; ++q) {
+                const int row = row0 + q;
                 float s = 0.f;
 #pragma unroll
-                for (int j = 0; j < 4; ++j) { const f32x4 v = xr[64 * j]; s += (v.x * v.x + v.y * v.y) + (v.z * v.z + v.w * v.w); }
+                for (int j = 0; j < 4; ++j) s += (v[q][j].x * v[q][j].x + v[q][j].y * v[q][j].y) + (v[q][j].z * v[q][j].z + v[q][j].w * v[q][j].w);
                 s = wave_sum(s);
-                if (lane == 0) ((float*)(p.ws + OFF_RSTD))[row] = 1.0f / sqrtf(s * (1.0f / 1024.0f) + EPS);
-                bf16_t* xbrow = row < MROWS ? (bf16_t*)(p.ws + OFF_XB) + (size_t)row * 1024 : (bf16_t*)(p.ws + OFF_XBM) + (size_t)(row - MROWS) * 1024;
-#pragma unroll
-                for (int j = 0; j < 4; ++j) { const f32x4 v = xr[64 * j]; u32x2 o; o.x = pk2(v.x, v.y); o.y = pk2(v.z, v.w); *(u32x2*)(xbrow + 256 * j + 4 * lane) = o; }
+                if (row < MROWS + 16) {
+                    if (lane == 0) ((float*)(p.ws + OFF_RSTD))[row] = 1.0f / sqrtf(s * (1.0f / 1024.0f) + EPS);
+                    bf16_t* xbrow = row < MROWS ? (bf16_t*)(p.ws + OFF_XB) + (size_t)row * 1024 : (bf16_t*)(p.ws + OFF_XBM) + (size_t)(row - MROWS) * 1024;
+#pragma unroll
+                    for (int j = 0; j < 4; ++j) { u32x2 o; o.x = pk2(v[q][j].x, v[q][j].y); o.y = pk2(v[q][j].z, v[q][j].w); *(u32x2*)(xbrow + 256 * j + 4 * lane) = o; }
+                }
             }
             continue;
         }
@@ -172,72 +193,6 @@
     }
 }
 
-template <int NI, bool HS>
-DI void gemm_tile(f32x16 (&acc)[NI][2], const bf16_t* __restrict__ Wt, const bf16_t* __restrict__ X, unsigned char* lds, const float (&hs)[2][3]) {
-    const int tid = opaque_tid(), lane = tid & 63, wave = tid >> 6, l31 = lane & 31, h = lane >> 5;
-    const int wn = wave & 1, wm = wave >> 1;
-    constexpr int SW = NI * 64 * G_ROWB, STAGE = SW + G_SX;
-    u32x4 wreg[NI];
-    u32x4 xreg[4];
-    const int prow = tid >> 3, pc = tid & 7;
-    const bf16_t* wp = Wt + (size_t)prow * 1024 + pc * 8;
-    const bf16_t* xp = X + (size_t)prow * 1024 + pc * 8;
-#define G_LOAD(kt_)                                                                                                  \
-    {                                                                                                                \
-        _Pragma("unroll") for (int i = 0; i < NI; ++i) wreg[i] = *(const u32x4*)(wp + (size_t)i * 64 * 1024 + (kt_) * 64); \
-        _Pragma("unroll") for (int i = 0; i < 4; ++i) xreg[i] = *(const u32x4*)(xp + (size_t)i * 64 * 1024 + (kt_) * 64);  \
-    }
-#define G_STORE(buf_)                                                                                                \
-    {                                                                                                                \
-        unsigned char* sW_ = lds + (buf_) * STAGE + prow * G_ROWB + pc * 16; unsigned char* sX_ = sW_ + SW;          \
-        _Pragma("unroll") for (int i = 0; i < NI; ++i) *(u32x4*)(sW_ + i * 64 * G_ROWB) = wreg[i];                   \
-        _Pragma("unroll") for (int i = 0; i < 4; ++i) *(u32x4*)(sX_ + i * 64 * G_ROWB) = xreg[i];                    \
-    }
-    G_LOAD(0);
-    G_STORE(0);
-    __syncthreads();
-    for (int kt = 0; kt < 16; ++kt) {
-        if (kt + 1 < 16) G_LOAD(kt + 1);
-        if (HS) {
-            if (kt == 4 || kt == 8 || kt == 12) {
-                const float s0 = kt == 4 ? hs[0][0] : (kt == 8 ? hs[0][1] : hs[0][2]);
-                const float s1 = kt == 4 ? hs[1][0] : (kt == 8 ? hs[1][1] : hs[1][2]);
-#pragma unroll
-                for (int n = 0; n < NI; ++n)
-#pragma unroll
-                    for (int i = 0; i < 16; ++i) { acc[n][0][i] *= s0; acc[n][1][i] *= s1; }
-            }
-        }
-        {
-            const unsigned char* sW = lds + (kt & 1) * STAGE + (wn * NI * 32 + l31) * G_ROWB + h * 16;
-            const unsigned char* sX = lds + (kt & 1) * STAGE + SW + (wm * 64 + l31) * G_ROWB + h * 16;
-#pragma unroll
-            for (int ks = 0; ks < 4; ++ks) {
-                const bf16x8 x0 = *(const bf16x8*)(sX + ks * 32), x1 = *(const bf16x8*)(sX + 32 * G_ROWB + ks * 32);
-#pragma unroll
-                for (int n = 0; n < NI; ++n) {
-                    const bf16x8 w = *(const bf16x8*)(sW + n * 32 * G_ROWB + ks * 32);
-                    acc[n][0] = MFMA32(w, x0, acc[n][0]); acc[n][1] = MFMA32(w, x1, acc[n][1]);
-                }
-            }
-        }
-        if (kt + 1 < 16) G_STORE((kt + 1) & 1);
-        __syncthreads();
-    }
-#undef G_LOAD
-#undef G_STORE
-}
-
-template <int NI>
-DI void zero_acc(f32x16 (&acc)[NI][2]) {
-#pragma unroll
-    for (int a = 0; a < NI; ++a)
-#pragma unroll
-        for (int b = 0; b < 2; ++b)
-#pragma unroll
-            for (int i = 0; i < 16; ++i) acc[a][b][i] = 0.f;
-}
-
 namespace pg8 {
 #define PG8_LAS __attribute__((address_space(3)))
 typedef unsigned short bf16_t;
@@ -253,7 +208,7 @@
 struct Unit { int pm, pn; };
 struct Gemm { const bf16_t* A; const bf16_t* Bt; int M, N, K; };
 
-template <class Epi, class Sched, bool ALIGN_EPI = false, bool SP2 = false>
+template <class Epi, class Sched, bool ALIGN_EPI = false, bool SP2 = false, bool HS = false>
 __device__ __forceinline__ void gemm_phase(PG8_LAS unsigned char* lds, const Gemm g, const Sched& S, const Epi& E) {
     const int tid = opaque_tid(), wid = __builtin_amdgcn_readfirstlane(tid >> 6), lane = tid & 63, wr = wid >> 2, wc = wid & 3, fr = lane & 15, fq = lane >> 4;
     const int K = g.K, nt = K / BK;
@@ -309,6 +264,22 @@
         const bool has_next = S.next(ui + 1, nxt);
         const char* nA = has_next ? (const char*)g.A + (size_t)nxt.pm * tstep : cA; const char* nB = has_next ? (const char*)g.Bt + (size_t)nxt.pn * tstep : cB;
         for (int t = 0; t < nt; t += 2) {
+            if constexpr (HS) {
+                if (t == 4 || t == 8 || t == 12) {
+                    const PG8_LAS float* tab = (const PG8_LAS float*)(lds + 147456);
+                    const int hj = (t >> 2) - 1;
+#pragma unroll
+                    for (int a = 0; a < 2; ++a)
+#pragma unroll
+                        for (int m = 0; m < 4; ++m) {
+                            const float s = tab[(a * 128 + wr * 64 + m * 16 + fr) * 4 + hj];
+#pragma unroll
+                            for (int b = 0; b < 2; ++b)
+#pragma unroll
+                                for (int n = 0; n < 2; ++n) acc[a][b][m][n] = acc[a][b][m][n] * s;
+                        }
+                }
+            }
             const bool last = (t == nt - 2);
             const char* a1 = cA + (size_t)(t + 1) * kstep;
             const char* a2 = last ? nA : cA + (size_t)(t + 2) * kstep; const char* b2 = last ? nB : cB + (size_t)(t + 2) * kstep;
@@ -373,7 +344,7 @@
 }
 }
 
-DI unsigned sig_u8(float z) { return (unsigned)(255.0f / (1.0f + __expf(-z)) + 0.5f); }
+DI unsigned sig_u8(float z) { return (unsigned)(255.0f * __builtin_amdgcn_rcpf(1.0f + __expf(-z)) + 0.5f); }
 struct SchedP1 {
     DI bool next(int i, pg8::Unit& u) const {
         constexpr int NT = 36;
@@ -396,8 +367,16 @@
     DI void a_ready(const pg8::Unit&) const {}
     DI void done(const pg8::Unit&) const {}
 };
+DI unsigned sig_u8x4(float a, float b, float c, float d) {
+    unsigned r = 0u;
+    r = __builtin_amdgcn_cvt_pk_u8_f32(255.0f * __builtin_amdgcn_rcpf(1.0f + __expf(-a)), 0, r);
+    r = __builtin_amdgcn_cvt_pk_u8_f32(255.0f * __builtin_amdgcn_rcpf(1.0f + __expf(-b)), 1, r);
+    r = __builtin_amdgcn_cvt_pk_u8_f32(255.0f * __builtin_amdgcn_rcpf(1.0f + __expf(-c)), 2, r);
+    r = __builtin_amdgcn_cvt_pk_u8_f32(255.0f * __builtin_amdgcn_rcpf(1.0f + __expf(-d)), 3, r);
+    return r;
+}
 struct EpiInProj {
-    static constexpr bool PERM = false, AFTER_DRAIN = false;
+    static constexpr bool PERM = true, AFTER_DRAIN = false;
     unsigned char* ws; unsigned char* dout;
     DI void operator()(const pg8::f32x4 (&acc)[2][2][4][2], const pg8::Unit& u, int wr, int wc, int fr, int fq) const {
         const int nt = u.pn;
@@ -421,49 +400,50 @@
             for (int m = 0; m < 4; ++m) {
                 const int tok = u.pm * 256 + ai * 128 + wr * 64 + m * 16 + fr;
                 const float rs = rstd[tok];
+                const float rsq = split == 0 ? rs * (0.125f * 1.4426950408889634f) : rs;
                 const int pos = 16 + (tok & 4095), b = tok >> 12, s = tok & 4095;
 #pragma unroll
-                for (int bj = 0; bj < 2; ++bj)
-#pragma unroll
-                    for (int n = 0; n < 2; ++n) {
-                        const int nb = nc0 + bj * 128 + wc * 32 + n * 16 + 4 * fq;
-                        float v[4];
-#pragma unroll
-                        for (int j = 0; j < 4; ++j) v[j] = acc[ai][bj][m][n][j] * rs;
-                        if (n == 0 && do_rope) {
-                            const float* cs = rope + ((size_t)pos * 8 + 4 * (fq & 1)) * 2;
-#pragma unroll
-                            for (int j = 0; j < 4; ++j) {
-                                const float other = __shfl_xor(v[j], 32);
-                                const float c = cs[2 * j], sn = cs[2 * j + 1];
-                                v[j] = fq < 2 ? (v[j] * c - other * sn) : (v[j] * c + other * sn);
-                            }
-                        }
-                        if (split == 2 || split == 6) {
-                            const int hshift = split == 2 ? 7 : 8, nheads = split == 2 ? 8 : 4, dvn = 1 << hshift;
-                            bf16_t* base = (bf16_t*)(ws + (split == 2 ? OFF_AVT : OFF_GVT));
-#pragma unroll
-                            for (int j = 0; j < 4; ++j) {
-                                const int nn = nb + j, hd = nn >> hshift, dv = nn & (dvn - 1);
-                                base[((size_t)(b * nheads + hd) * dvn + dv) * 4096 + s] = f2bf(v[j]);
-                            }
-                        } else if (split >= 9) {
-                            const unsigned o = sig_u8(v[0]) | (sig_u8(v[1]) << 8) | (sig_u8(v[2]) << 16) | (sig_u8(v[3]) << 24);
-                            *(unsigned*)(ws + (split == 9 ? OFF_SGA : OFF_SGB) + (size_t)tok * 1024 + nb) = o;
-                        } else {
-                            bf16_t* dst; int ld;
-                            switch (split) {
-                                case 0: dst = (bf16_t*)(dout + DO_AQ); ld = 1024; break;
-                                case 1: dst = (bf16_t*)(ws + OFF_AK); ld = 1024; break;
-                                case 3: dst = (bf16_t*)(ws + OFF_AZ); ld = 1024; break;
-                                case 4: dst = (bf16_t*)(dout + DO_GQ); ld = 512; break;
-                                case 5: dst = (bf16_t*)(dout + DO_GK); ld = 512; break;
-                                default: dst = (bf16_t*)(ws + OFF_GZ); ld = 1024; break;
-                            }
-                            u32x2 o; o.x = pk2(v[0], v[1]); o.y = pk2(v[2], v[3]);
-                            *(u32x2*)(dst + (size_t)tok * ld + nb) = o;
+                for (int bj = 0; bj < 2; ++bj) {
+                    const int nb = nc0 + bj * 128 + wc * 32 + 8 * fq;
+                    float v[8];
+#pragma unroll
+                    for (int j = 0; j < 4; ++j) { v[j] = acc[ai][bj][m][0][j] * rsq; v[4 + j] = acc[ai][bj][m][1][j] * rsq; }
+                    if (do_rope) {
+                        const f32x4* cs = (const f32x4*)(rope + (size_t)pos * 16);
+                        const f32x4 c01 = cs[0], c23 = cs[1], c45 = cs[2], c67 = cs[3];
+                        const float cc[8] = {c01.x, c01.z, c23.x, c23.z, c45.x, c45.z, c67.x, c67.z};
+                        const float sn[8] = {c01.y, c01.w, c23.y, c23.w, c45.y, c45.w, c67.y, c67.w};
+#pragma unroll
+                        for (int j = 0; j < 8; ++j) {
+                            const float other = __shfl_xor(v[j], 16);
+                            const float r0 = v[j] * cc[j] - other * sn[j], r1 = v[j] * cc[j] + other * sn[j];
+                            v[j] = fq == 0 ? r0 : (fq == 1 ? r1 : v[j]);
                         }
                     }
+                    if (split == 2 || split == 6) {
+                        const int hshift = split == 2 ? 7 : 8, nheads = split == 2 ? 8 : 4, dvn = 1 << hshift;
+                        bf16_t* base = (bf16_t*)(ws + (split == 2 ? OFF_AVT : OFF_GVT));
+                        const int hd = nb >> hshift, dv0 = nb & (dvn - 1);
+                        bf16_t* dst = base + ((size_t)(b * nheads + hd) * dvn + dv0) * 4096 + s;
+#pragma unroll
+                        for (int j = 0; j < 8; ++j) dst[(size_t)j * 4096] = f2bf(v[j]);
+                    } else if (split >= 9) {
+                        u32x2 o; o.x = sig_u8x4(v[0], v[1], v[2], v[3]); o.y = sig_u8x4(v[4], v[5], v[6], v[7]);
+                        *(u32x2*)(ws + (split == 9 ? OFF_SGA : OFF_SGB) + (size_t)tok * 1024 + nb) = o;
+                    } else {
+                        bf16_t* dst; int ld;
+                        switch (split) {
+                            case 0: dst = (bf16_t*)(dout + DO_AQ); ld = 1024; break;
+                            case 1: dst = (bf16_t*)(ws + OFF_AK); ld = 1024; break;
+                            case 3: dst = (bf16_t*)(ws + OFF_AZ); ld = 1024; break;
+                            case 4: dst = (bf16_t*)(dout + DO_GQ); ld = 512; break;
+                            case 5: dst = (bf16_t*)(dout + DO_GK); ld = 512; break;
+                            default: dst = (bf16_t*)(ws + OFF_GZ); ld = 1024; break;
+                        }
+                        u32x4 o; o.x = pk2(v[0], v[1]); o.y = pk2(v[2], v[3]); o.z = pk2(v[4], v[5]); o.w = pk2(v[6], v[7]);
+                        *(u32x4*)(dst + (size_t)tok * ld + nb) = o;
+                    }
+                }
             }
     }
 };
@@ -477,10 +457,14 @@
     const bf16_t* ap = xb + (row0 + l15) * 1024 + khalf * 512 + 8 * g;
     const bf16_t* bp = wt + (size_t)l15 * 1024 + khalf * 512 + 8 * g;
     f32x4 acc = (f32x4){0.f, 0.f, 0.f, 0.f};
-#pragma unroll 4
-    for (int ks = 0; ks < 16; ++ks) {
-        const bf16x8 a = *(const bf16x8*)(ap + ks * 32), bb = *(const bf16x8*)(bp + ks * 32);
-        acc = MFMA16(a, bb, acc);
+    {
+        bf16x8 av[16], bv[16];
+#pragma unroll
+        for (int ks = 0; ks < 16; ++ks) { av[ks] = *(const bf16x8*)(ap + ks * 32); bv[ks] = *(const bf16x8*)(bp + ks * 32); }
+        f32x4 acc2 = (f32x4){0.f, 0.f, 0.f, 0.f};
+#pragma unroll
+        for (int ks = 0; ks < 16; ks += 2) { acc = MFMA16(av[ks], bv[ks], acc); acc2 = MFMA16(av[ks + 1], bv[ks + 1], acc2); }
+        acc = acc + acc2;
     }
     f32x4* red = (f32x4*)lds;
     __syncthreads();
@@ -580,17 +564,18 @@
         if (tid < nrows * 2) ((u32x4*)lds)[tid] = ((const u32x4*)glr)[tid];
         __syncthreads();
         float bsum = 0.f;
-        bf16_t kc[8], qc[8], kn[8], qn[8];
-#pragma unroll
-        for (int rr = 0; rr < 8; ++rr) { kc[rr] = kin[(size_t)rr * 512]; qc[rr] = meta ? (bf16_t)0 : qp[(size_t)rr * 512]; }
-        for (int r0 = 0; r0 < nrows; r0 += 8) {
-            if (r0 + 8 < nrows) {
-#pragma unroll
-                for (int rr = 0; rr < 8; ++rr) { kn[rr] = kin[(size_t)(r0 + 8 + rr) * 512]; qn[rr] = meta ? (bf16_t)0 : qp[(size_t)(r0 + 8 + rr) * 512]; }
-            }
-            float kt8[8];
-#pragma unroll
-            for (int rr = 0; rr < 8; ++rr) {
+        constexpr int GR = 16;
+        bf16_t kc[GR], qc[GR], kn[GR], qn[GR];
+#pragma unroll
+        for (int rr = 0; rr < GR; ++rr) { kc[rr] = kin[(size_t)rr * 512]; qc[rr] = meta ? (bf16_t)0 : qp[(size_t)rr * 512]; }
+        for (int r0 = 0; r0 < nrows; r0 += GR) {
+            if (r0 + GR < nrows) {
+#pragma unroll
+                for (int rr = 0; rr < GR; ++rr) { kn[rr] = kin[(size_t)(r0 + GR + rr) * 512]; qn[rr] = meta ? (bf16_t)0 : qp[(size_t)(r0 + GR + rr) * 512]; }
+            }
+            float kt8[GR];
+#pragma unroll
+            for (int rr = 0; rr < GR; ++rr) {
                 const int r = r0 + rr;
                 const u32x4* g4 = (const u32x4*)(lds + r * 32);
                 const u32x4 ga = g4[0], gb = g4[1];
@@ -607,10 +592,14 @@
                 kout[(size_t)r * 512] = f2bf(kt);
                 if (!meta) qp[(size_t)r * 512] = f2bf(bf2f(qc[rr]) * 0.08838834764831845f * eb);
             }
-            u32x4 o; o.x = pk2(kt8[0], kt8[1]); o.y = pk2(kt8[2], kt8[3]); o.z = pk2(kt8[4], kt8[5]); o.w = pk2(kt8[6], kt8[7]);
-            *(u32x4*)(ktt + r0) = o;
-#pragma unroll
-            for (int rr = 0; rr < 8; ++rr) { kc[rr] = kn[rr]; qc[rr] = qn[rr]; }
+#pragma unroll
+            for (int hh8 = 0; hh8 < GR / 8; ++hh8) {
+                u32x4 o; o.x = pk2(kt8[8 * hh8 + 0], kt8[8 * hh8 + 1]); o.y = pk2(kt8[8 * hh8 + 2], kt8[8 * hh8 + 3]);
+                o.z = pk2(kt8[8 * hh8 + 4], kt8[8 * hh8 + 5]); o.w = pk2(kt8[8 * hh8 + 6], kt8[8 * hh8 + 7]);
+                *(u32x4*)(ktt + r0 + 8 * hh8) = o;
+            }
+#pragma unroll
+            for (int rr = 0; rr < GR; ++rr) { kc[rr] = kn[rr]; qc[rr] = qn[rr]; }
         }
         if (meta) {
             ((float*)(ws + OFF_DECM))[col] = expf(bsum);
@@ -627,14 +616,14 @@
 }
 
 constexpr int A_KROWB = 272, A_VROWB = 144, A_KB = 64 * A_KROWB, A_VB = 128 * A_VROWB, A_STAGE = A_KB + A_VB;
+DI float max3f(float a, float b, float c) { float r; asm("v_max3_f32 %0, %1, %2, %3" : "=v"(r) : "v"(a), "v"(b), "v"(c)); return r; }
 DI void attn_s(const unsigned char* sK, int tt, int qb, int qs, int sub, int l31, int h,
                const bf16x8 (&qf)[4], f32x16 (&O)[4], float& m, float& l, bf16x8 (&pb)[4]) {
-    const float SC = 0.125f * 1.4426950408889634f;
     f32x16 st[2];
 #pragma unroll
     for (int k2 = 0; k2 < 2; ++k2)
 #pragma unroll
-        for (int i = 0; i < 16; ++i) st[k2][i] = 0.f;
+        for (int i = 0; i < 16; ++i) st[k2][i] = -m;
     {
         const unsigned char* kb = sK + l31 * A_KROWB + (sub * 64 + 8 * h) * 2;
         bf16x8 ka[4], kc[4];
@@ -663,28 +652,32 @@
                 if (key > qs) st[k2][i] = -INFINITY;
             }
     }
-    f32x16 mv;
-#pragma unroll
-    for (int i = 0; i < 16; ++i) mv[i] = fmaxf(st[0][i], st[1][i]);
-    float mx = fmaxf(fmaxf(fmaxf(fmaxf(mv[0], mv[1]), mv[2]), fmaxf(fmaxf(mv[3], mv[4]), mv[5])), fmaxf(fmaxf(mv[6], mv[7]), mv[8]));
-    mx = fmaxf(mx, fmaxf(fmaxf(fmaxf(mv[9], mv[10]), mv[11]), fmaxf(fmaxf(mv[12], mv[13]), mv[14])));
-    mx = fmaxf(mx, mv[15]);
-    mx = fmaxf(mx, __shfl_xor(mx, 32));
-    const float mcand = fmaxf(m, mx);
-    if (__builtin_amdgcn_ballot_w64((mcand - m) * SC > 8.0f) != 0ull) {
-        const float alpha = __builtin_amdgcn_exp2f((m - mcand) * SC);
-        m = mcand;
+    float mx;
+    {
+        float t[11];
+#pragma unroll
+        for (int i = 0; i < 5; ++i) t[i] = max3f(st[0][3 * i], st[0][3 * i + 1], st[0][3 * i + 2]);
+#pragma unroll
+        for (int i = 0; i < 5; ++i) t[5 + i] = max3f(st[1][3 * i], st[1][3 * i + 1], st[1][3 * i + 2]);
+        t[10] = fmaxf(st[0][15], st[1][15]);
+        const float u0 = max3f(t[0], t[1], t[2]), u1 = max3f(t[3], t[4], t[5]), u2 = max3f(t[6], t[7], t[8]);
+        mx = max3f(max3f(u0, u1, u2), t[9], t[10]);
+    }
+    mx = xor32_max(mx);
+    if (tt == 0 || __builtin_amdgcn_ballot_w64(mx > 8.0f) != 0ull) {
+        const float delta = tt == 0 ? mx : fmaxf(mx, 0.f);
+        const float alpha = __builtin_amdgcn_exp2f(-delta);
+        m += delta;
         l *= alpha;
 #pragma unroll
         for (int d = 0; d < 4; ++d) O[d] = O[d] * alpha;
-    }
-    const float mc = m * SC;
-#pragma unroll
-    for (int k2 = 0; k2 < 2; ++k2) {
-        st[k2] = st[k2] * SC - mc;
+#pragma unroll
+        for (int k2 = 0; k2 < 2; ++k2) st[k2] = st[k2] - delta;
+    }
+#pragma unroll
+    for (int k2 = 0; k2 < 2; ++k2)
 #pragma unroll
         for (int i = 0; i < 16; ++i) st[k2][i] = __builtin_amdgcn_exp2f(st[k2][i]);
-    }
     {
         const f32x16 sv = st[0] + st[1];
         const float ps = (((sv[0] + sv[1]) + (sv[2] + sv[3])) + ((sv[4] + sv[5]) + (sv[6] + sv[7]))) + (((sv[8] + sv[9]) + (sv[10] + sv[11])) + ((sv[12] + sv[13]) + (sv[14] + sv[15])));
@@ -729,7 +722,7 @@
     }
 }
 
-DI void attn_item(const Params& p, unsigned char* lds, int b, int hd, int qb) {
+DI void attn_item(const Params& p, unsigned char* lds, int b, int hd, int qb, float lam) {
     const int tid = opaque_tid(), lane = tid & 63, wave = tid >> 6, l31 = lane & 31, h = lane >> 5;
     const int sub = wave >> 2, rt = wave & 3;
     const bf16_t* aq = (const bf16_t*)((unsigned char*)p.out + DO_AQ);
@@ -748,7 +741,7 @@
     for (int d = 0; d < 4; ++d)
 #pragma unroll
         for (int i = 0; i < 16; ++i) O[d][i] = 0.f;
-    float m = -INFINITY, l = 0.f;
+    float m = 0.f, l = 0.f;
     const int T = 2 * qb + 3;
     u32x4 k0r[2], v0r[2];
     const int krow_ = tid >> 4, kc_ = tid & 15, vdv_ = tid >> 3, vc_ = tid & 7;
@@ -774,55 +767,62 @@
         const bf16_t* vm_ = avTm + (size_t)(hd * 128 + vdv_) * 64 + vc_ * 8;
         v0r[0] = *(const u32x4*)vm_; v0r[1] = *(const u32x4*)(vm_ + 64 * 64);
     }
+    u32x4 k1r[2], v1r[2];
+    A_LOAD_REAL(k1r, v1r);
+#pragma unroll
+    for (int ks = 0; ks < 4; ++ks) asm volatile("" : "+v"(qf[ks]));
     A_STORE(k0r, v0r, 0);
     __syncthreads();
     bf16x8 pb[4];
     int bc = 0, bp = 2, bn = 1;
-    for (int tt = 0; tt < T; ++tt) {
+    {
+        attn_s(lds + bc * A_STAGE, 0, qb, qs, sub, l31, h, qf, O, m, l, pb);
+        attn_pv(lds + bc * A_STAGE + A_KB, l31, h, pb, O);
+        A_STORE(k1r, v1r, bn);
+        __syncthreads();
+        bp = bc; bc = bn; bn = (bn == 2) ? 0 : bn + 1;
+    }
+    for (int tt = 1; tt < T; ++tt) {
         if (tt + 1 < T) A_LOAD_REAL(k0r, v0r);
-        if (sub == 0) {
-            attn_s(lds + bc * A_STAGE, tt, qb, qs, sub, l31, h, qf, O, m, l, pb);
-            attn_pv(lds + bc * A_STAGE + A_KB, l31, h, pb, O);
-        } else {
-            if (tt > 0) attn_pv(lds + bp * A_STAGE + A_KB, l31, h, pb, O);
-            attn_s(lds + bc * A_STAGE, tt, qb, qs, sub, l31, h, qf, O, m, l, pb);
-        }
+        attn_s(lds + bc * A_STAGE, tt, qb, qs, sub, l31, h, qf, O, m, l, pb);
+        attn_pv(lds + bc * A_STAGE + A_KB, l31, h, pb, O);
         if (tt + 1 < T) A_STORE(k0r, v0r, bn);
         __syncthreads();
         bp = bc; bc = bn; bn = (bn == 2) ? 0 : bn + 1;
     }
-    if (sub == 1) attn_pv(lds + bp * A_STAGE + A_KB, l31, h, pb, O);
-    __syncthreads();
+
 #undef A_LOAD_REAL
 #undef A_STORE
-    float lam;
-    {
-        const float a_ = wave_sum(p.lq1[lane] * p.lk1[lane]);
-        const float b_ = wave_sum(p.lq2[lane] * p.lk2[lane]);
-        lam = expf(a_) - expf(b_) + 0.2f;
-    }
-    const float ltot = l + __shfl_xor(l, 32);
+    const float ltot = xor32_sum(l);
     const float linv = 1.0f / ltot;
     float* ex = (float*)lds;
     if (sub == 1) {
 #pragma unroll
-        for (int d = 0; d < 4; ++d)
-#pragma unroll
-            for (int i = 0; i < 16; ++i) { ex[(rt * 32 + l31) * 129 + d * 32 + (i & 3) + 8 * (i >> 2) + 4 * h] = O[d][i] * linv; if (i == 15) __builtin_amdgcn_sched_barrier(0); }
+        for (int d = 0; d < 4; ++d) {
+#pragma unroll
+            for (int g = 0; g < 4; ++g) {
+                f32x4 t; t.x = O[d][4 * g] * linv; t.y = O[d][4 * g + 1] * linv; t.z = O[d][4 * g + 2] * linv; t.w = O[d][4 * g + 3] * linv;
+                *(f32x4*)(ex + (rt * 32 + l31) * 132 + d * 32 + 8 * g + 4 * h) = t;
+            }
+            __builtin_amdgcn_sched_barrier(0);
+        }
     }
     __syncthreads();
     if (sub == 0) {
         float ss = 0.f;
 #pragma unroll
-        for (int d = 0; d < 4; ++d)
-#pragma unroll
-            for (int i = 0; i < 16; ++i) {
-                const float o2 = ex[(rt * 32 + l31) * 129 + d * 32 + (i & 3) + 8 * (i >> 2) + 4 * h];
-                const float o = O[d][i] * linv - lam * o2;
-                O[d][i] = o; ss += o * o;
-                if (i == 15) __builtin_amdgcn_sched_barrier(0);
-            }
-        ss += __shfl_xor(ss, 32);
+        for (int d = 0; d < 4; ++d) {
+#pragma unroll
+            for (int g = 0; g < 4; ++g) {
+                const f32x4 t = *(const f32x4*)(ex + (rt * 32 + l31) * 132 + d * 32 + 8 * g + 4 * h);
+                const float o0 = O[d][4 * g] * linv - lam * t.x, o1 = O[d][4 * g + 1] * linv - lam * t.y;
+                const float o2 = O[d][4 * g + 2] * linv - lam * t.z, o3 = O[d][4 * g + 3] * linv - lam * t.w;
+                O[d][4 * g] = o0; O[d][4 * g + 1] = o1; O[d][4 * g + 2] = o2; O[d][4 * g + 3] = o3;
+                ss += (o0 * o0 + o1 * o1) + (o2 * o2 + o3 * o3);
+            }
+            __builtin_amdgcn_sched_barrier(0);
+        }
+        ss = xor32_sum(ss);
         const float rstd = 1.0f / sqrtf(ss * (1.0f / 128.0f) + EPS);
 #pragma unroll
         for (int d = 0; d < 4; ++d)
@@ -841,12 +841,12 @@
 }
 
 constexpr int L_KROWB = 272, L_VROWB = 144, L_SROWB = 272;
-constexpr int GLA_DL = 4;
+constexpr int GLA_DL = 2;
 #define L_BAR() { asm volatile("s_waitcnt lgkmcnt(0)" ::: "memory"); __builtin_amdgcn_s_barrier(); asm volatile("" ::: "memory"); }
 template <int DL>
 DI void gla_item(const Params& p, unsigned char* lds, int b, int hh, int sl) {
     constexpr int SLW = 32 * DL, NVP = SLW / 64;
-    constexpr int L_K = 0, L_V = 64 * L_KROWB, L_S = L_V + SLW * L_VROWB;
+    constexpr int L_K = 0, L_V = 64 * L_KROWB, L_S = L_V + SLW * L_VROWB, L_KT = L_S + SLW * L_SROWB;
     const int tid = opaque_tid(), lane = tid & 63, wave = tid >> 6, l15 = lane & 15, g = lane >> 4;
     const int tt = wave & 3, dvt = wave >> 2;
     unsigned char* ws = p.ws;
@@ -858,161 +858,180 @@
     const float* dec = (const float*)(ws + OFF_DEC);
     bf16_t* gz = (bf16_t*)(ws + OFF_GZ);
     float* ssqb = (float*)(ws + OFF_SSQB);
-    unsigned char* sK = lds + L_K; unsigned char* sV = lds + L_V; unsigned char* sS = lds + L_S;
+    unsigned char* sK = lds + L_K; unsigned char* sV = lds + L_V; unsigned char* sS = lds + L_S; unsigned char* sKT = lds + L_KT;
     for (int i = tid; i < SLW * L_SROWB / 4; i += 512) ((unsigned*)sS)[i] = 0u;
     f32x4 sacc[DL][2];
 #pragma unroll
     for (int dl = 0; dl < DL; ++dl)
 #pragma unroll
         for (int c = 0; c < 2; ++c) sacc[dl][c] = (f32x4){0.f, 0.f, 0.f, 0.f};
-    u32x4 nk[2]; u32x4 nv[NVP]; bf16x8 nq[4]; bf16x8 nkt[2][2]; float nd[2]; u32x2 ngz[DL];
+    u32x4 nkA[2]; u32x4 nvA[NVP]; bf16x8 nqA[4]; u32x4 nktA[2]; float ndA[2]; u32x2 ngzA[DL];
+    u32x4 nkB[2]; u32x4 nvB[NVP]; bf16x8 nqB[4]; u32x4 nktB[2]; float ndB[2]; u32x2 ngzB[DL];
     const int cc0 = 16 * (2 * tt) + l15;
     const int dv0 = 16 * (dvt * DL);
     const int krow_ = tid >> 4, kc_ = tid & 15, vdv_ = tid >> 3, vc_ = tid & 7;
     const bf16_t* kp = gk + ((size_t)b * 4096 + krow_) * 512 + hh * 128 + kc_ * 8;
     const bf16_t* vp_ = gvT + ((size_t)(b * 4 + hh) * 256 + sl * SLW + vdv_) * 4096 + vc_ * 8;
-    const bf16_t* ktp = ktt + ((size_t)(b * 4 + hh) * 128 + cc0) * 4096 + 8 * g;
+    const bf16_t* ktp = ktt + ((size_t)(b * 4 + hh) * 128 + vdv_) * 4096 + vc_ * 8;
     const float* dp = dec + (size_t)b * 64 * 512 + hh * 128 + cc0;
     const bf16_t* qp = gq + ((size_t)b * 4096 + 16 * tt + l15) * 512 + hh * 128 + 8 * g;
     bf16_t* gzp = gz + ((size_t)b * 4096 + 16 * tt + l15) * 1024 + hh * 256 + sl * SLW + dv0 + 4 * g;
-#define L_LOAD_META()                                                                                                         \
+#define L_LOAD_META(S)                                                                                                         \
     {                                                                                                                         \
         const bf16_t* km_ = (const bf16_t*)(ws + OFF_KTM) + (size_t)krow_ * 512 + hh * 128 + kc_ * 8;                         \
-        nk[0] = *(const u32x4*)km_; nk[1] = *(const u32x4*)(km_ + 32 * 512);                                                  \
+        nk##S[0] = *(const u32x4*)km_; nk##S[1] = *(const u32x4*)(km_ + 32 * 512);                                                  \
         _Pragma("unroll") for (int i = 0; i < NVP; ++i)                                                                       \
-            nv[i] = *(const u32x4*)((const bf16_t*)(ws + OFF_GVTM) + (size_t)(hh * 256 + sl * SLW + vdv_ + 64 * i) * 64 + vc_ * 8); \
-        _Pragma("unroll") for (int ct = 0; ct < 2; ++ct) _Pragma("unroll") for (int ks = 0; ks < 2; ++ks)                     \
-            nkt[ct][ks] = *(const bf16x8*)((const bf16_t*)(ws + OFF_KTTM) + (size_t)(hh * 128 + cc0 + 16 * ct) * 64 + 32 * ks + 8 * g); \
-        _Pragma("unroll") for (int ct = 0; ct < 2; ++ct) nd[ct] = ((const float*)(ws + OFF_DECM))[hh * 128 + cc0 + 16 * ct];  \
-        _Pragma("unroll") for (int ks = 0; ks < 4; ++ks) nq[ks] = (bf16x8){0, 0, 0, 0, 0, 0, 0, 0};                           \
-        _Pragma("unroll") for (int dl = 0; dl < DL; ++dl) ngz[dl] = (u32x2){0u, 0u};                                          \
-    }
-#define L_LOAD_REAL()                                                                                                         \
+            nv##S[i] = *(const u32x4*)((const bf16_t*)(ws + OFF_GVTM) + (size_t)(hh * 256 + sl * SLW + vdv_ + 64 * i) * 64 + vc_ * 8); \
+        _Pragma("unroll") for (int i = 0; i < 2; ++i)                                                                         \
+            nkt##S[i] = *(const u32x4*)((const bf16_t*)(ws + OFF_KTTM) + (size_t)(hh * 128 + vdv_ + 64 * i) * 64 + vc_ * 8);     \
+        _Pragma("unroll") for (int ct = 0; ct < 2; ++ct) nd##S[ct] = ((const float*)(ws + OFF_DECM))[hh * 128 + cc0 + 16 * ct];  \
+        _Pragma("unroll") for (int ks = 0; ks < 4; ++ks) nq##S[ks] = (bf16x8){0, 0, 0, 0, 0, 0, 0, 0};                           \
+        _Pragma("unroll") for (int dl = 0; dl < DL; ++dl) ngz##S[dl] = (u32x2){0u, 0u};                                          \
+    }
+#define L_LOAD_REAL(S)                                                                                                         \
     {                                                                                                                         \
-        nk[0] = *(const u32x4*)kp; nk[1] = *(const u32x4*)(kp + 32 * 512); kp += 64 * 512;                                    \
-        _Pragma("unroll") for (int i = 0; i < NVP; ++i) nv[i] = *(const u32x4*)(vp_ + (size_t)(64 * i) * 4096);               \
+        nk##S[0] = *(const u32x4*)kp; nk##S[1] = *(const u32x4*)(kp + 32 * 512); kp += 64 * 512;                                    \
+        _Pragma("unroll") for (int i = 0; i < NVP; ++i) nv##S[i] = *(const u32x4*)(vp_ + (size_t)(64 * i) * 4096);               \
         vp_ += 64;                                                                                                            \
-        _Pragma("unroll") for (int ct = 0; ct < 2; ++ct) _Pragma("unroll") for (int ks = 0; ks < 2; ++ks)                     \
-            nkt[ct][ks] = *(const bf16x8*)(ktp + (size_t)(16 * ct) * 4096 + 32 * ks);                                         \
+        _Pragma("unroll") for (int i = 0; i < 2; ++i) nkt##S[i] = *(const u32x4*)(ktp + (size_t)(64 * i) * 4096);              \
         ktp += 64;                                                                                                            \
-        nd[0] = dp[0]; nd[1] = dp[16]; dp += 512;                                                                             \
-        _Pragma("unroll") for (int ks = 0; ks < 4; ++ks) nq[ks] = *(const bf16x8*)(qp + 32 * ks);                             \
+        nd##S[0] = dp[0]; nd##S[1] = dp[16]; dp += 512;                                                                             \
+        _Pragma("unroll") for (int ks = 0; ks < 4; ++ks) nq##S[ks] = *(const bf16x8*)(qp + 32 * ks);                             \
         qp += 64 * 512;                                                                                                       \
-        _Pragma("unroll") for (int dl = 0; dl < DL; ++dl) ngz[dl] = *(const u32x2*)(gzp + 16 * dl);                           \
+        _Pragma("unroll") for (int dl = 0; dl < DL; ++dl) ngz##S[dl] = *(const u32x2*)(gzp + 16 * dl);                           \
         gzp += 64 * 1024;                                                                                                     \
     }
-#define L_STORE()                                                                                                             \
+#define L_STORE(S)                                                                                                             \
     {                                                                                                                         \
         _Pragma("unroll") for (int i = 0; i < 2; ++i) { const int pi = tid + 512 * i, row = pi >> 4, c = pi & 15;              \
-            *(u32x4*)(sK + row * L_KROWB + c * 16) = nk[i]; }                                                                 \
-        _Pragma("unroll") for (int i = 0; i < NVP; ++i) *(u32x4*)(sV + (vdv_ + 64 * i) * L_VROWB + vc_ * 16) = nv[i];          \
-    }
-    L_LOAD_META();
-    L_STORE();
-    for (int n = 0; n <= 64; ++n) {
-        bf16x8 cq[4], ckt[2][2]; float cd[2]; u32x2 cgz[DL];
-#pragma unroll
-        for (int ks = 0; ks < 4; ++ks) cq[ks] = nq[ks];
-#pragma unroll
-        for (int ct = 0; ct < 2; ++ct) { cd[ct] = nd[ct]; ckt[ct][0] = nkt[ct][0]; ckt[ct][1] = nkt[ct][1]; }
-#pragma unroll
-        for (int dl = 0; dl < DL; ++dl) cgz[dl] = ngz[dl];
-        L_BAR();
-        if (n + 1 <= 64) L_LOAD_REAL();
-        if (n > 0) {
-            f32x4 at[4];
-#pragma unroll
-            for (int jt = 0; jt < 4; ++jt) at[jt] = (f32x4){0.f, 0.f, 0.f, 0.f};
-            {
-                const unsigned char* kb = sK + l15 * L_KROWB + 16 * g;
-                bf16x8 ka[8], kc[8];
-#pragma unroll
-                for (int i = 0; i < 8; ++i) ka[i] = *(const bf16x8*)(kb + (i & 3) * 16 * L_KROWB + (i >> 2) * 64);
-                __builtin_amdgcn_sched_barrier(0);
-#pragma unroll
-                for (int i = 0; i < 8; ++i) kc[i] = *(const bf16x8*)(kb + (i & 3) * 16 * L_KROWB + (2 + (i >> 2)) * 64);
-                __builtin_amdgcn_sched_barrier(0);
-#pragma unroll
-                for (int i = 0; i < 8; ++i) at[i & 3] = MFMA16(ka[i], cq[i >> 2], at[i & 3]);
-                __builtin_amdgcn_sched_barrier(0);
-#pragma unroll
-                for (int i = 0; i < 8; ++i) at[i & 3] = MFMA16(kc[i], cq[2 + (i >> 2)], at[i & 3]);
-            }
-            const int tl = 16 * tt + l15;
-#pragma unroll
-            for (int jt = 0; jt < 4; ++jt)
-#pragma unroll
-                for (int i = 0; i < 4; ++i) if (16 * jt + 4 * g + i > tl) at[jt][i] = 0.f;
-            bf16x8 pa[2];
-#pragma unroll
-            for (int s2 = 0; s2 < 2; ++s2) {
-                u32x4 t;
-                t.x = pk2(at[2 * s2][0], at[2 * s2][1]); t.y = pk2(at[2 * s2][2], at[2 * s2][3]);
-                t.z = pk2(at[2 * s2 + 1][0], at[2 * s2 + 1][1]); t.w = pk2(at[2 * s2 + 1][2], at[2 * s2 + 1][3]);
-                pa[s2] = __builtin_bit_cast(bf16x8, t);
-            }
-            const size_t row = (size_t)b * 4096 + (n - 1) * 64 + 16 * tt + l15;
-#pragma unroll
-            for (int dl = 0; dl < DL; ++dl) {
-                const int dvr = dv0 + 16 * dl + l15;
-                f32x4 o = (f32x4){0.f, 0.f, 0.f, 0.f};
-                {
-                    u32x4 vv[2]; bf16x8 sf[4];
-#pragma unroll
-                    for (int s2 = 0; s2 < 2; ++s2) {
-                        const unsigned char* vp = sV + dvr * L_VROWB + (32 * s2 + 4 * g) * 2;
-                        const u32x2 lo = *(const u32x2*)vp, hi = *(const u32x2*)(vp + 32);
-                        vv[s2].x = lo.x; vv[s2].y = lo.y; vv[s2].z = hi.x; vv[s2].w = hi.y;
-                    }
-#pragma unroll
-                    for (int ks = 0; ks < 4; ++ks) sf[ks] = *(const bf16x8*)(sS + dvr * L_SROWB + (ks * 32 + 8 * g) * 2);
-                    __builtin_amdgcn_sched_barrier(0);
-                    f32x4 o2 = (f32x4){0.f, 0.f, 0.f, 0.f};
-                    o = MFMA16(__builtin_bit_cast(bf16x8, vv[0]), pa[0], o);
-                    o2 = MFMA16(sf[0], cq[0], o2);
-                    o = MFMA16(__builtin_bit_cast(bf16x8, vv[1]), pa[1], o);
-                    o2 = MFMA16(sf[1], cq[1], o2);
-                    o = MFMA16(sf[2], cq[2], o);
-                    o2 = MFMA16(sf[3], cq[3], o2);
-                    o = o + o2;
-                }
-                float ss = (o[0] * o[0] + o[1] * o[1]) + (o[2] * o[2] + o[3] * o[3]);
-                ss += __shfl_xor(ss, 16); ss += __shfl_xor(ss, 32);
-                u32x2 ov;
-                ov.x = pk2(o[0] * siluf_(bflo(cgz[dl].x)), o[1] * siluf_(bfhi(cgz[dl].x)));
-                ov.y = pk2(o[2] * siluf_(bflo(cgz[dl].y)), o[3] * siluf_(bfhi(cgz[dl].y)));
-                *(u32x2*)(gz + row * 1024 + hh * 256 + sl * SLW + dv0 + 16 * dl + 4 * g) = ov;
-                if (g == 0) ssqb[(row * 4 + hh) * 16 + sl * 2 * DL + dvt * DL + dl] = ss;
-            }
-        }
-        bf16x8 vfs[DL][2];
-#pragma unroll
-        for (int dl = 0; dl < DL; ++dl)
-#pragma unroll
-            for (int ks = 0; ks < 2; ++ks) vfs[dl][ks] = *(const bf16x8*)(sV + (dv0 + 16 * dl + l15) * L_VROWB + (32 * ks + 8 * g) * 2);
-        __builtin_amdgcn_sched_barrier(0);
-#pragma unroll
-        for (int dl = 0; dl < DL; ++dl) {
-#pragma unroll
-            for (int ks = 0; ks < 2; ++ks) {
-                sacc[dl][0] = MFMA16(vfs[dl][ks], ckt[0][ks], sacc[dl][0]);
-                sacc[dl][1] = MFMA16(vfs[dl][ks], ckt[1][ks], sacc[dl][1]);
-            }
-#pragma unroll
-            for (int ct = 0; ct < 2; ++ct)
-#pragma unroll
-                for (int i = 0; i < 4; ++i) sacc[dl][ct][i] *= cd[ct];
-        }
-        L_BAR();
-#pragma unroll
-        for (int dl = 0; dl < DL; ++dl)
-#pragma unroll
-            for (int ct = 0; ct < 2; ++ct)
-#pragma unroll
-                for (int i = 0; i < 4; ++i)
-                    *(bf16_t*)(sS + (dv0 + 16 * dl + 4 * g + i) * L_SROWB + (cc0 + 16 * ct) * 2) = f2bf(sacc[dl][ct][i]);
-        if (n + 1 <= 64) L_STORE();
-    }
+            *(u32x4*)(sK + row * L_KROWB + c * 16) = nk##S[i]; }                                                                 \
+        _Pragma("unroll") for (int i = 0; i < NVP; ++i) *(u32x4*)(sV + (vdv_ + 64 * i) * L_VROWB + vc_ * 16) = nv##S[i];          \
+        _Pragma("unroll") for (int i = 0; i < 2; ++i) *(u32x4*)(sKT + (vdv_ + 64 * i) * L_VROWB + vc_ * 16) = nkt##S[i];          \
+    }
+    L_LOAD_META(A);
+    L_LOAD_REAL(B);
+    L_STORE(A);
+#define GLA_STEP(n_, C, O) {                                                                                         \
+        bf16x8 cq[4]; float cd[2]; u32x2 cgz[DL]; \
+_Pragma("unroll") \
+        for (int ks = 0; ks < 4; ++ks) cq[ks] = nq##C[ks]; \
+_Pragma("unroll") \
+        for (int ct = 0; ct < 2; ++ct) { cd[ct] = nd##C[ct]; } \
+_Pragma("unroll") \
+        for (int dl = 0; dl < DL; ++dl) cgz[dl] = ngz##C[dl]; \
+_Pragma("unroll") \
+        for (int ks = 0; ks < 4; ++ks) asm volatile("" : "+v"(cq[ks])); \
+_Pragma("unroll") \
+        for (int ct = 0; ct < 2; ++ct) { asm volatile("" : "+v"(cd[ct])); } \
+_Pragma("unroll") \
+        for (int dl = 0; dl < DL; ++dl) asm volatile("" : "+v"(cgz[dl])); \
+        L_BAR(); \
+        if ((n_) + 2 <= 64) L_LOAD_REAL(C); \
+        if ((n_) > 0) { \
+            f32x4 at[4]; \
+_Pragma("unroll") \
+            for (int jt = 0; jt < 4; ++jt) at[jt] = (f32x4){0.f, 0.f, 0.f, 0.f}; \
+            { \
+                const unsigned char* kb = sK + l15 * L_KROWB + 16 * g; \
+                bf16x8 ka[8], kc[8]; \
+_Pragma("unroll") \
+                for (int i = 0; i < 8; ++i) ka[i] = *(const bf16x8*)(kb + (i & 3) * 16 * L_KROWB + (i >> 2) * 64); \
+                __builtin_amdgcn_sched_barrier(0); \
+_Pragma("unroll") \
+                for (int i = 0; i < 8; ++i) kc[i] = *(const bf16x8*)(kb + (i & 3) * 16 * L_KROWB + (2 + (i >> 2)) * 64); \
+                __builtin_amdgcn_sched_barrier(0); \
+_Pragma("unroll") \
+                for (int i = 0; i < 8; ++i) at[i & 3] = MFMA16(ka[i], cq[i >> 2], at[i & 3]); \
+                __builtin_amdgcn_sched_barrier(0); \
+_Pragma("unroll") \
+                for (int i = 0; i < 8; ++i) at[i & 3] = MFMA16(kc[i], cq[2 + (i >> 2)], at[i & 3]); \
+            } \
+            const int tl = 16 * tt + l15; \
+_Pragma("unroll") \
+            for (int jt = 0; jt < 4; ++jt) \
+_Pragma("unroll") \
+                for (int i = 0; i < 4; ++i) if (16 * jt + 4 * g + i > tl) at[jt][i] = 0.f; \
+            bf16x8 pa[2]; \
+_Pragma("unroll") \
+            for (int s2 = 0; s2 < 2; ++s2) { \
+                u32x4 t; \
+                t.x = pk2(at[2 * s2][0], at[2 * s2][1]); t.y = pk2(at[2 * s2][2], at[2 * s2][3]); \
+                t.z = pk2(at[2 * s2 + 1][0], at[2 * s2 + 1][1]); t.w = pk2(at[2 * s2 + 1][2], at[2 * s2 + 1][3]); \
+                pa[s2] = __builtin_bit_cast(bf16x8, t); \
+            } \
+            const size_t row = (size_t)b * 4096 + ((n_) - 1) * 64 + 16 * tt + l15; \
+_Pragma("unroll") \
+            for (int dl = 0; dl < DL; ++dl) { \
+                const int dvr = dv0 + 16 * dl + l15; \
+                f32x4 o = (f32x4){0.f, 0.f, 0.f, 0.f}; \
+                { \
+                    u32x4 vv[2]; bf16x8 sf[4]; \
+_Pragma("unroll") \
+                    for (int s2 = 0; s2 < 2; ++s2) { \
+                        const unsigned char* vp = sV + dvr * L_VROWB + (32 * s2 + 4 * g) * 2; \
+                        const u32x2 lo = *(const u32x2*)vp, hi = *(const u32x2*)(vp + 32); \
+                        vv[s2].x = lo.x; vv[s2].y = lo.y; vv[s2].z = hi.x; vv[s2].w = hi.y; \
+                    } \
+_Pragma("unroll") \
+                    for (int ks = 0; ks < 4; ++ks) sf[ks] = *(const bf16x8*)(sS + dvr * L_SROWB + (ks * 32 + 8 * g) * 2); \
+                    __builtin_amdgcn_sched_barrier(0); \
+                    f32x4 o2 = (f32x4){0.f, 0.f, 0.f, 0.f}; \
+                    o = MFMA16(__builtin_bit_cast(bf16x8, vv[0]), pa[0], o); \
+                    o2 = MFMA16(sf[0], cq[0], o2); \
+                    o = MFMA16(__builtin_bit_cast(bf16x8, vv[1]), pa[1], o); \
+                    o2 = MFMA16(sf[1], cq[1], o2); \
+                    o = MFMA16(sf[2], cq[2], o); \
+                    o2 = MFMA16(sf[3], cq[3], o2); \
+                    o = o + o2; \
+                } \
+                float ss = (o[0] * o[0] + o[1] * o[1]) + (o[2] * o[2] + o[3] * o[3]); \
+                ss = xor16_sum(ss); ss = xor32_sum(ss); \
+                u32x2 ov; \
+                ov.x = pk2(o[0] * siluf_(bflo(cgz[dl].x)), o[1] * siluf_(bfhi(cgz[dl].x))); \
+                ov.y = pk2(o[2] * siluf_(bflo(cgz[dl].y)), o[3] * siluf_(bfhi(cgz[dl].y))); \
+                *(u32x2*)(gz + row * 1024 + hh * 256 + sl * SLW + dv0 + 16 * dl + 4 * g) = ov; \
+                if (g == 0) ssqb[(row * 4 + hh) * 16 + sl * 2 * DL + dvt * DL + dl] = ss; \
+            } \
+        } \
+        bf16x8 vfs[DL][2]; \
+_Pragma("unroll") \
+        for (int dl = 0; dl < DL; ++dl) \
+_Pragma("unroll") \
+            for (int ks = 0; ks < 2; ++ks) vfs[dl][ks] = *(const bf16x8*)(sV + (dv0 + 16 * dl + l15) * L_VROWB + (32 * ks + 8 * g) * 2); \
+        bf16x8 ckt[2][2]; \
+        _Pragma("unroll") \
+        for (int ct = 0; ct < 2; ++ct) \
+        _Pragma("unroll") \
+            for (int ks = 0; ks < 2; ++ks) ckt[ct][ks] = *(const bf16x8*)(sKT + (cc0 + 16 * ct) * L_VROWB + (32 * ks + 8 * g) * 2); \
+        __builtin_amdgcn_sched_barrier(0); \
+_Pragma("unroll") \
+        for (int dl = 0; dl < DL; ++dl) { \
+_Pragma("unroll") \
+            for (int ks = 0; ks < 2; ++ks) { \
+                sacc[dl][0] = MFMA16(vfs[dl][ks], ckt[0][ks], sacc[dl][0]); \
+                sacc[dl][1] = MFMA16(vfs[dl][ks], ckt[1][ks], sacc[dl][1]); \
+            } \
+_Pragma("unroll") \
+            for (int ct = 0; ct < 2; ++ct) \
+_Pragma("unroll") \
+                for (int i = 0; i < 4; ++i) sacc[dl][ct][i] *= cd[ct]; \
+        } \
+        L_BAR(); \
+_Pragma("unroll") \
+        for (int dl = 0; dl < DL; ++dl) \
+_Pragma("unroll") \
+            for (int ct = 0; ct < 2; ++ct) \
+_Pragma("unroll") \
+                for (int i = 0; i < 4; ++i) \
+                    *(bf16_t*)(sS + (dv0 + 16 * dl + 4 * g + i) * L_SROWB + (cc0 + 16 * ct) * 2) = f2bf(sacc[dl][ct][i]); \
+        if ((n_) + 1 <= 64) L_STORE(O); \
+    }
+    for (int n2 = 0; n2 <= 64; n2 += 2) {
+        GLA_STEP(n2, A, B);
+        if (n2 + 1 > 64) break;
+        GLA_STEP(n2 + 1, B, A);
+    }
+#undef GLA_STEP
 #undef L_LOAD_META
 #undef L_LOAD_REAL
 #undef L_STORE
@@ -1021,12 +1040,19 @@
 
 DI void phase2(const Params& p, unsigned char* lds) {
     const int tid = opaque_tid();
+    float lam;
+    {
+        const int lane = tid & 63;
+        const float a_ = wave_sum(p.lq1[lane] * p.lk1[lane]);
+        const float b_ = wave_sum(p.lq2[lane] * p.lk2[lane]);
+        lam = __uint_as_float((unsigned)__builtin_amdgcn_readfirstlane((int)__float_as_uint(expf(a_) - expf(b_) + 0.2f)));
+    }
     volatile unsigned* sItem = (volatile unsigned*)(lds + LDS_ITEM);
     constexpr unsigned NSL = 8 / GLA_DL, N_GLA = 2 * NSL, N_ATT = 128;
     if (tid == 0) sItem[1] = 0u;
     for (;;) {
         if (tid == 0) {
-            unsigned* heads = (unsigned*)(p.ws + OFF_CTR);
+            unsigned* heads = (unsigned*)(p.ws + OFF_XBAR + 15360);
             const unsigned x0 = (unsigned)__builtin_amdgcn_s_getreg((3 << 11) | 20) & 7u;
             unsigned k = sItem[1], it = 0xffffffffu;
             while (k < 8u) {
@@ -1043,7 +1069,7 @@
         if (item == 0xffffffffu) break;
         const unsigned x = item >> 16, idx = item & 0xffffu;
         if (idx < N_GLA) { const unsigned gi = x * N_GLA + idx; gla_item<GLA_DL>(p, lds, gi / (4 * NSL), (gi / NSL) & 3, gi % NSL); }
-        else { const unsigned a = idx - N_GLA, pair = 4 * x + (a >> 5); attn_item(p, lds, pair & 3, pair >> 2, 31 - (int)(a & 31)); }
+        else { const unsigned a = idx - N_GLA, pair = 4 * x + (a >> 5); attn_item(p, lds, pair & 3, pair >> 2, 31 - (int)(a & 31), lam); }
     }
 }
 
@@ -1051,18 +1077,28 @@
     const int tid = opaque_tid(), lane = tid & 63, wave = tid >> 6;
     const float* ssqb = (const float*)(p.ws + OFF_SSQB);
     bf16_t* gz = (bf16_t*)(p.ws + OFF_GZ);
-    for (int it = blockIdx.x; it < MROWS / 8; it += gridDim.x) {
-        const size_t row = (size_t)it * 8 + wave;
-        float s = ssqb[(row * 4 + (lane >> 4)) * 16 + (lane & 15)];
-        s += __shfl_xor(s, 1); s += __shfl_xor(s, 2); s += __shfl_xor(s, 4); s += __shfl_xor(s, 8);
-        const float r = 1.0f / sqrtf(s * (1.0f / 256.0f) + EPS);
-        u32x4* ptr = (u32x4*)(gz + row * 1024 + lane * 16);
-#pragma unroll
-        for (int j = 0; j < 2; ++j) {
-            u32x4 u = ptr[j], o;
-            o.x = pk2(bflo(u.x) * r, bfhi(u.x) * r); o.y = pk2(bflo(u.y) * r, bfhi(u.y) * r);
-            o.z = pk2(bflo(u.z) * r, bfhi(u.z) * r); o.w = pk2(bflo(u.w) * r, bfhi(u.w) * r);
-            ptr[j] = o;
+    for (int it = blockIdx.x; it < MROWS / 32; it += gridDim.x) {
+        const size_t row0 = (size_t)it * 32 + wave * 4;
+        u32x4 u[4][2]; float s[4];
+#pragma unroll
+        for (int q = 0; q < 4; ++q) {
+            const u32x4* ptr = (const u32x4*)(gz + (row0 + q) * 1024 + lane * 16);
+            u[q][0] = ptr[0]; u[q][1] = ptr[1];
+            s[q] = ssqb[((row0 + q) * 4 + (lane >> 4)) * 16 + (lane & 15)];
+        }
+#pragma unroll
+        for (int q = 0; q < 4; ++q) {
+            float t = s[q];
+            t += __shfl_xor(t, 1); t += __shfl_xor(t, 2); t += __shfl_xor(t, 4); t += __shfl_xor(t, 8);
+            const float r = 1.0f / sqrtf(t * (1.0f / 256.0f) + EPS);
+            u32x4* ptr = (u32x4*)(gz + (row0 + q) * 1024 + lane * 16);
+#pragma unroll
+            for (int j = 0; j < 2; ++j) {
+                const u32x4 a = u[q][j]; u32x4 o;
+                o.x = pk2(bflo(a.x) * r, bfhi(a.x) * r); o.y = pk2(bflo(a.y) * r, bfhi(a.y) * r);
+                o.z = pk2(bflo(a.z) * r, bfhi(a.z) * r); o.w = pk2(bflo(a.w) * r, bfhi(a.w) * r);
+                ptr[j] = o;
+            }
         }
     }
 }
@@ -1070,7 +1106,7 @@
 template <int PASS>
 struct EpiMerge {
     static constexpr bool PERM = false, AFTER_DRAIN = false;
-    unsigned char* ws;
+    unsigned char* ws; const PG8_LAS float* tab;
     DI void operator()(const pg8::f32x4 (&acc)[2][2][4][2], const pg8::Unit& u, int wr, int wc, int fr, int fq) const {
         const unsigned char* sg = ws + (PASS == 0 ? OFF_SGB : OFF_SGA);
         bf16_t* merged = (bf16_t*)(ws + OFF_AK);
@@ -1085,7 +1121,7 @@
                     for (int n = 0; n < 2; ++n) {
                         const size_t off = tok * 1024 + u.pn * 256 + bj * 128 + wc * 32 + n * 16 + 4 * fq;
                         const unsigned ug = *(const unsigned*)(sg + off);
-                        const float q = 1.0f / 255.0f;
+                        const float q = (PASS == 0 ? tab[(ai * 128 + wr * 64 + m * 16 + fr) * 4 + 3] : 1.0f) * (1.0f / 255.0f);
                         float m0 = (float)(ug & 255u) * q * acc[ai][bj][m][n][0], m1 = (float)((ug >> 8) & 255u) * q * acc[ai][bj][m][n][1];
                         float m2 = (float)((ug >> 16) & 255u) * q * acc[ai][bj][m][n][2], m3 = (float)(ug >> 24) * q * acc[ai][bj][m][n][3];
                         if (PASS == 1) { const u32x2 t = *(const u32x2*)(merged + off); m0 += bflo(t.x); m1 += bfhi(t.x); m2 += bflo(t.y); m3 += bfhi(t.y); }
@@ -1118,7 +1154,7 @@
                         acc[ai][bj][m][n] = o;
                         ss += (o.x * o.x + o.y * o.y) + (o.z * o.z + o.w * o.w);
                     }
-                ss += __shfl_xor(ss, 16); ss += __shfl_xor(ss, 32);
+                ss = xor16_sum(ss); ss = xor32_sum(ss);
                 if (fq == 0) ssqh[tok * 16 + u.pn * 4 + wc] = ss;
             }
         asm volatile("s_waitcnt vmcnt(0)" ::: "memory");
@@ -1158,13 +1194,31 @@
 DI void phase3(const Params& p, unsigned char* lds) {
     SchedSq S;
     {
+        pg8::Unit u0; S.next(0, u0);
+        const int tid = opaque_tid();
+        float* tabw = (float*)(lds + 147456);
+        if (tid < 256) {
+            const float* sp = (const float*)(p.ws + OFF_SSQB) + ((size_t)u0.pm * 256 + tid) * 64;
+            float r[4];
+#pragma unroll
+            for (int hh = 0; hh < 4; ++hh) {
+                const f32x4 a = *(const f32x4*)(sp + hh * 16), b2 = *(const f32x4*)(sp + hh * 16 + 4), c = *(const f32x4*)(sp + hh * 16 + 8), d = *(const f32x4*)(sp + hh * 16 + 12);
+                const float s = ((a.x + a.y) + (a.z + a.w)) + ((b2.x + b2.y) + (b2.z + b2.w)) + ((c.x + c.y) + (c.z + c.w)) + ((d.x + d.y) + (d.z + d.w));
+                r[hh] = 1.0f / sqrtf(s * (1.0f / 256.0f) + EPS);
+            }
+            f32x4 o; o.x = r[0] / r[1]; o.y = r[1] / r[2]; o.z = r[2] / r[3]; o.w = r[3];
+            *(f32x4*)(tabw + tid * 4) = o;
+        }
+        __syncthreads();
+    }
+    {
         pg8::Gemm g; g.A = (const bf16_t*)(p.ws + OFF_GZ); g.Bt = (const bf16_t*)(p.ws + OFF_WB_T); g.M = MROWS; g.N = 1024; g.K = 1024;
-        EpiMerge<0> E; E.ws = p.ws;
-        pg8::gemm_phase<EpiMerge<0>, SchedSq, true, true>((PG8_LAS unsigned char*)lds, g, S, E);
+        EpiMerge<0> E; E.ws = p.ws; E.tab = (const PG8_LAS float*)(lds + 147456);
+        pg8::gemm_phase<EpiMerge<0>, SchedSq, true, true, true>((PG8_LAS unsigned char*)lds, g, S, E);
     }
     {
         pg8::Gemm g; g.A = (const bf16_t*)(p.ws + OFF_AZ); g.Bt = (const bf16_t*)(p.ws + OFF_WA_T); g.M = MROWS; g.N = 1024; g.K = 1024;
-        EpiMerge<1> E; E.ws = p.ws;
+        EpiMerge<1> E; E.ws = p.ws; E.tab = (const PG8_LAS float*)(lds + 147456);
         pg8::gemm_phase<EpiMerge<1>, SchedSq, true, true>((PG8_LAS unsigned char*)lds, g, S, E);
     }
 }
@@ -1286,7 +1340,6 @@
     phase1(p, lds); GRID_BARRIER();
     phase15(p, lds); GRID_BARRIER();
     phase2(p, lds); GRID_BARRIER();
-    phase25(p, lds); GRID_BARRIER();
     phase3(p, lds); GRID_BARRIER();
     phase4(p, lds);
 #endif
@@ -1305,7 +1358,6 @@
         if (cus <= 0) cus = 256;
         grid = cus * per_cu;
     }
-    hipMemsetAsync((unsigned char*)d_ws + OFF_CTR, 0, 256, stream);
     hipMemsetAsync((unsigned char*)d_ws + OFF_XBAR, 0, 16384, stream);
     Params p{};
     p.x = (const float*)d_in[0]; p.meta = (const float*)d_in[1]; p.norm_w = (const float*)d_in[2]; p.w_in = (const float*)d_in[3];
```
